# Kernel tuning notes

Hardware: AMD Instinct MI355X
Metric: run time of the kernel (lower is better)

The kernel has to match this reference:

```python
"""Hybrid bidirectional encoder layer (DEPTH layers, parallel head groups).

Per layer (sandwich RMSNorm around every sub-layer, macaron FFN pair):
  h = x + 1/2 * Post1(SwiGLU_1(Pre1(x)))
  h = h + Post2(W_out[ Norm_A(NA(.)) | Norm_B(SG(.)) | Norm_M(MemXAttn(.)) ])
  h = h + 1/2 * Post3(SwiGLU_2(Pre3(h)))
  h = FinalNorm(h)
All three token mixers read the same normalised input through ONE combined
input projection whose columns are partitioned among the head groups:
  A: 2-D neighbourhood attention on the (ROWS x GRID_W) token grid, window
     min(8, ROWS) x 16 clamped at borders, learned per-head 2-D relative bias.
  B: chunked gMLP spatial gating, u * (W_s LN(v) + b), chunks of 128 positions,
     full (bidirectional) 128x128 W_s per group.
  M: cross-attention (4 heads) into 256 memory tokens.
Inputs: x (BATCH, SEQ, D_MODEL), mem (BATCH, 256, D_MODEL), per-layer weights
stacked along a leading DEPTH axis. Output: (BATCH, SEQ, D_MODEL).
"""
import jax, jax.numpy as jnp
from jax import lax

D_MODEL = 2048
BATCH = 4
SEQ = 4096
DEPTH = 1

GRID_W = 64
N_MEM = 256
HEAD_DIM = 128
NA_HEADS = 8
NA_WIN_ROWS = 8
NA_WIN_COLS = 16
SG_GROUPS = 4
SG_CHUNK = 128
MEM_HEADS = 4
D_NA = NA_HEADS * HEAD_DIM
D_SG = SG_GROUPS * HEAD_DIM
D_MEM = MEM_HEADS * HEAD_DIM
D_MIX = D_NA + D_SG + D_MEM
D_IN = 3 * D_NA + 2 * D_SG + D_MEM
D_FF = 5632
EPS = 1e-6
NEG_INF = -1e30


def _rmsnorm(x, g):
    xf = x.astype(jnp.float32)
    y = xf * lax.rsqrt(jnp.mean(xf * xf, axis=-1, keepdims=True) + EPS)
    return (y * g.astype(jnp.float32)).astype(x.dtype)


def _layernorm(x, g, b):
    xf = x.astype(jnp.float32)
    mu = jnp.mean(xf, axis=-1, keepdims=True)
    var = jnp.mean(jnp.square(xf - mu), axis=-1, keepdims=True)
    y = (xf - mu) * lax.rsqrt(var + EPS)
    return (y * g.astype(jnp.float32) + b.astype(jnp.float32)).astype(x.dtype)


def _swiglu(x, w_gate_up, w_down):
    gu = x @ w_gate_up
    g, u = jnp.split(gu, 2, axis=-1)
    return (jax.nn.silu(g) * u) @ w_down


def _neighbourhood_attention(q, k, v, rpb):
    B, T, H, Dh = q.shape
    rows = T // GRID_W
    kh = min(NA_WIN_ROWS, rows)
    qg = q.reshape(B, rows, GRID_W, H, Dh)
    kg = k.reshape(B, rows, GRID_W, H, Dh)
    vg = v.reshape(B, rows, GRID_W, H, Dh)
    r = jnp.arange(rows)
    row_start = jnp.clip(r - kh // 2, 0, rows - kh)
    key_rows = row_start[:, None] + jnp.arange(kh)[None, :]
    k_blk = kg[:, key_rows]
    v_blk = vg[:, key_rows]
    c = jnp.arange(GRID_W)
    col_start = jnp.clip(c - NA_WIN_COLS // 2, 0, GRID_W - NA_WIN_COLS)
    col_in = (c[None, :] >= col_start[:, None]) & (c[None, :] < col_start[:, None] + NA_WIN_COLS)
    dr = key_rows - r[:, None]
    dc = jnp.clip(c[None, :] - c[:, None], -(NA_WIN_COLS - 1), NA_WIN_COLS - 1)
    bias = rpb[:, dr[:, None, :, None] + (NA_WIN_ROWS - 1),
               dc[None, :, None, :] + (NA_WIN_COLS - 1)]
    scale = Dh ** -0.5
    s = jnp.einsum('brqhd,brikhd->bhrqik', qg, k_blk).astype(jnp.float32) * scale
    s = s + bias[None].astype(jnp.float32)
    s = jnp.where(col_in[None, None, None, :, None, :], s, NEG_INF)
    p = jax.nn.softmax(s.reshape(B, H, rows, GRID_W, kh * GRID_W), axis=-1)
    p = p.reshape(B, H, rows, GRID_W, kh, GRID_W).astype(v.dtype)
    o = jnp.einsum('bhrqik,brikhd->brqhd', p, v_blk)
    return o.reshape(B, T, H * Dh)


def _spatial_gating(z, ln_g, ln_b, w_s, b_s):
    B, T, _ = z.shape
    n = T // SG_CHUNK
    u, vv = jnp.split(z, 2, axis=-1)
    vv = vv.reshape(B, n, SG_CHUNK, SG_GROUPS, HEAD_DIM)
    vv = _layernorm(vv, ln_g, ln_b)
    mixed = jnp.einsum('gpq,bnqgc->bnpgc', w_s, vv) + b_s.T[None, None, :, :, None]
    return u * mixed.reshape(B, T, D_SG)


def _memory_attention(q, mem_n, w_mem_kv):
    B, M, _ = mem_n.shape
    kv = mem_n @ w_mem_kv
    km, vm = jnp.split(kv, 2, axis=-1)
    km = km.reshape(B, M, MEM_HEADS, HEAD_DIM)
    vm = vm.reshape(B, M, MEM_HEADS, HEAD_DIM)
    s = jnp.einsum('bthd,bmhd->bhtm', q, km).astype(jnp.float32) * (HEAD_DIM ** -0.5)
    p = jax.nn.softmax(s, axis=-1).astype(vm.dtype)
    o = jnp.einsum('bhtm,bmhd->bthd', p, vm)
    return o.reshape(q.shape[0], q.shape[1], D_MEM)


def _mixer(xn, mem_n, w_in, w_mem_kv, na_rpb, sg_ln_gain, sg_ln_bias, sg_w_spatial,
           sg_b_spatial, out_norm_na, out_norm_sg, out_norm_mem, w_out):
    B, T, _ = xn.shape
    proj = xn @ w_in
    q_na, k_na, v_na, z_sg, q_mem = jnp.split(
        proj, [D_NA, 2 * D_NA, 3 * D_NA, 3 * D_NA + 2 * D_SG], axis=-1)
    shp = (B, T, NA_HEADS, HEAD_DIM)
    y_na = _neighbourhood_attention(q_na.reshape(shp), k_na.reshape(shp), v_na.reshape(shp), na_rpb)
    y_sg = _spatial_gating(jax.nn.gelu(z_sg), sg_ln_gain, sg_ln_bias, sg_w_spatial, sg_b_spatial)
    y_mem = _memory_attention(q_mem.reshape(B, T, MEM_HEADS, HEAD_DIM), mem_n, w_mem_kv)
    y = jnp.concatenate([_rmsnorm(y_na, out_norm_na),
                         _rmsnorm(y_sg, out_norm_sg),
                         _rmsnorm(y_mem, out_norm_mem)], axis=-1)
    return y @ w_out


def setup_inputs(seed: int = 0) -> dict:
    key = jax.random.key(seed)
    ks = jax.random.split(key, 32)
    L = DEPTH

    def nrm(k, shape, scale):
        return jax.random.normal(k, shape, jnp.float32) * scale

    def gain(k, shape):
        return 1.0 + 0.05 * jax.random.normal(k, shape, jnp.float32)

    return {
        "x": nrm(ks[0], (BATCH, SEQ, D_MODEL), 1.0),
        "mem": nrm(ks[1], (BATCH, N_MEM, D_MODEL), 1.0),
        "ffn1_norm_pre": gain(ks[2], (L, D_MODEL)),
        "ffn1_w_gate_up": nrm(ks[3], (L, D_MODEL, 2 * D_FF), D_MODEL ** -0.5),
        "ffn1_w_down": nrm(ks[4], (L, D_FF, D_MODEL), D_FF ** -0.5),
        "ffn1_norm_post": gain(ks[5], (L, D_MODEL)),
        "mix_norm_pre": gain(ks[6], (L, D_MODEL)),
        "mem_norm": gain(ks[7], (L, D_MODEL)),
        "w_in": nrm(ks[8], (L, D_MODEL, D_IN), D_MODEL ** -0.5),
        "w_mem_kv": nrm(ks[9], (L, D_MODEL, 2 * D_MEM), D_MODEL ** -0.5),
        "na_rpb": nrm(ks[10], (L, NA_HEADS, 2 * NA_WIN_ROWS - 1, 2 * NA_WIN_COLS - 1), 0.1),
        "sg_ln_gain": gain(ks[11], (L, SG_GROUPS, HEAD_DIM)),
        "sg_ln_bias": nrm(ks[12], (L, SG_GROUPS, HEAD_DIM), 0.02),
        "sg_w_spatial": nrm(ks[13], (L, SG_GROUPS, SG_CHUNK, SG_CHUNK), SG_CHUNK ** -0.5),
        "sg_b_spatial": nrm(ks[14], (L, SG_GROUPS, SG_CHUNK), 0.02),
        "out_norm_na": gain(ks[15], (L, D_NA)),
        "out_norm_sg": gain(ks[16], (L, D_SG)),
        "out_norm_mem": gain(ks[17], (L, D_MEM)),
        "w_out": nrm(ks[18], (L, D_MIX, D_MODEL), D_MIX ** -0.5),
        "mix_norm_post": gain(ks[19], (L, D_MODEL)),
        "ffn2_norm_pre": gain(ks[20], (L, D_MODEL)),
        "ffn2_w_gate_up": nrm(ks[21], (L, D_MODEL, 2 * D_FF), D_MODEL ** -0.5),
        "ffn2_w_down": nrm(ks[22], (L, D_FF, D_MODEL), D_FF ** -0.5),
        "ffn2_norm_post": gain(ks[23], (L, D_MODEL)),
        "final_norm": gain(ks[24], (L, D_MODEL)),
    }


def reference(x, mem, ffn1_norm_pre, ffn1_w_gate_up, ffn1_w_down, ffn1_norm_post,
              mix_norm_pre, mem_norm, w_in, w_mem_kv, na_rpb, sg_ln_gain, sg_ln_bias,
              sg_w_spatial, sg_b_spatial, out_norm_na, out_norm_sg, out_norm_mem, w_out,
              mix_norm_post, ffn2_norm_pre, ffn2_w_gate_up, ffn2_w_down, ffn2_norm_post,
              final_norm):
    h = x
    for l in range(DEPTH):
        f = _swiglu(_rmsnorm(h, ffn1_norm_pre[l]), ffn1_w_gate_up[l], ffn1_w_down[l])
        h = h + 0.5 * _rmsnorm(f, ffn1_norm_post[l])
        xn = _rmsnorm(h, mix_norm_pre[l])
        mem_n = _rmsnorm(mem, mem_norm[l])
        m = _mixer(xn, mem_n, w_in[l], w_mem_kv[l], na_rpb[l], sg_ln_gain[l], sg_ln_bias[l],
                   sg_w_spatial[l], sg_b_spatial[l], out_norm_na[l], out_norm_sg[l],
                   out_norm_mem[l], w_out[l])
        h = h + _rmsnorm(m, mix_norm_post[l])
        f = _swiglu(_rmsnorm(h, ffn2_norm_pre[l]), ffn2_w_gate_up[l], ffn2_w_down[l])
        h = h + 0.5 * _rmsnorm(f, ffn2_norm_post[l])
        h = _rmsnorm(h, final_norm[l])
    return h
```

## Files before the change

kernel.hip:

```cpp
#include <hip/hip_runtime.h>
#include <hip/hip_cooperative_groups.h>
#include <cstdio>
namespace cg = cooperative_groups;

#ifndef MULTI_LAUNCH
#define MULTI_LAUNCH 0
#endif
#ifndef NAIVE_GEMM
#define NAIVE_GEMM 0
#endif
#ifndef NAIVE_P5
#define NAIVE_P5 0
#endif

#ifndef PROBE_PH
#define PROBE_PH (-1)
#define PROBE_N 0
#endif

#ifndef P5_REP_PRE
#define P5_REP_PRE 1
#define P5_REP_NA 1
#define P5_REP_MEM 1
#define P5_REP_SG 1
#endif
#define LAS __attribute__((address_space(3)))
typedef unsigned short bf16_t;
typedef short bf16x8 __attribute__((ext_vector_type(8)));
typedef float f32x4 __attribute__((ext_vector_type(4)));
typedef unsigned u32x4 __attribute__((ext_vector_type(4)));
typedef unsigned u32x2 __attribute__((ext_vector_type(2)));

constexpr int MTOK = 16384, DM = 2048, DFF = 5632, NGU = 11264, SEQ = 4096;
constexpr int PROJ_LD = 3072, VT_LD = 16384;
constexpr float EPS = 1e-6f;
constexpr float LOG2E = 1.4426950408889634f;
constexpr float QSCALE = 0.08838834764831845f * LOG2E;
constexpr int NPHASE = 12;
constexpr int LDS_BYTES = 156 * 1024;

constexpr size_t WS_WGU1 = 0;
constexpr size_t WS_WD1 = WS_WGU1 + (size_t)NGU * DM * 2;
constexpr size_t WS_WIN = WS_WD1 + (size_t)DM * DFF * 2;
constexpr size_t WS_WMKV = WS_WIN + (size_t)4608 * DM * 2;
constexpr size_t WS_WOUT = WS_WMKV + (size_t)1024 * DM * 2;
constexpr size_t WS_WGU2 = WS_WOUT + (size_t)DM * DM * 2;
constexpr size_t WS_WD2 = WS_WGU2 + (size_t)NGU * DM * 2;
constexpr size_t WS_WSB = WS_WD2 + (size_t)DM * DFF * 2;
constexpr size_t WS_MEMN = WS_WSB + (size_t)4 * 128 * 128 * 2;
constexpr size_t WS_KM = WS_MEMN + (size_t)1024 * DM * 2;
constexpr size_t WS_VMT = WS_KM + (size_t)1024 * 512 * 2;
constexpr size_t WS_XN = WS_VMT + (size_t)512 * 1024 * 2;
constexpr size_t WS_H = WS_XN + (size_t)MTOK * DM * 2;
constexpr size_t WS_PROJ = WS_H;
constexpr size_t WS_VT = WS_H + (size_t)MTOK * PROJ_LD * 2;
constexpr size_t WS_F = WS_H + (size_t)MTOK * DFF * 2;
constexpr size_t WS_END = WS_F + (size_t)MTOK * DM * 2;
static_assert(WS_VT + (size_t)1536 * VT_LD * 2 <= WS_F, "overlay");
constexpr size_t WS_BAR = WS_END;
constexpr size_t WS_RS = WS_BAR + 16384;
constexpr size_t WS_TOTAL = WS_RS + (size_t)MTOK * 4;
static_assert(WS_TOTAL <= (size_t)536870912, "workspace");

__device__ __forceinline__ unsigned pk2(float lo, float hi) { unsigned r; asm("v_cvt_pk_bf16_f32 %0, %1, %2" : "=v"(r) : "v"(lo), "v"(hi)); return r; }
__device__ __forceinline__ float bflo(unsigned u) { return __uint_as_float(u << 16); }
__device__ __forceinline__ float bfhi(unsigned u) { return __uint_as_float(u & 0xffff0000u); }
__device__ __forceinline__ float bf1(bf16_t b) { return __uint_as_float(((unsigned)b) << 16); }
__device__ __forceinline__ float wave_sum(float v) {
#pragma unroll
    for (int o = 1; o < 64; o <<= 1) v += __shfl_xor(v, o);
    return v;
}
__device__ __forceinline__ float fexp2(float x) { return __builtin_amdgcn_exp2f(x); }
__device__ __forceinline__ float frcp(float x) { return __builtin_amdgcn_rcpf(x); }
__device__ __forceinline__ float gelu_tanh(float x) {
    const float t = x * (1.0f + 0.044715f * x * x);
    return x * frcp(1.0f + fexp2(t * (-2.0f * 0.7978845608028654f * LOG2E)));
}
__device__ __forceinline__ float silu_mul(float g, float u) { return g * frcp(1.0f + fexp2(g * (-LOG2E))) * u; }
__device__ __forceinline__ f32x4 mfma16(bf16x8 a, bf16x8 b, f32x4 c) { return __builtin_amdgcn_mfma_f32_16x16x32_bf16(a, b, c, 0, 0, 0); }

struct OutBf {
    bf16_t* base; int ld; int act; float sc;
    __device__ __forceinline__ f32x4 xf(f32x4 v) const {
        v = v * sc;
        if (act) { v.x = gelu_tanh(v.x); v.y = gelu_tanh(v.y); v.z = gelu_tanh(v.z); v.w = gelu_tanh(v.w); }
        return v;
    }
    __device__ __forceinline__ void st4(int row, int col, f32x4 v) const {
        v = xf(v); u32x2 w; w.x = pk2(v.x, v.y); w.y = pk2(v.z, v.w);
        *(u32x2*)(base + (size_t)row * ld + col) = w;
    }
    __device__ __forceinline__ void st8(int row, int col, f32x4 a, f32x4 b) const {
        a = xf(a); b = xf(b); u32x4 w; w.x = pk2(a.x, a.y); w.y = pk2(a.z, a.w); w.z = pk2(b.x, b.y); w.w = pk2(b.z, b.w);
        *(u32x4*)(base + (size_t)row * ld + col) = w;
    }
};
__device__ __forceinline__ OutBf p4_sel(int job, int pm, int pn, bf16_t* proj, bf16_t* vt, bf16_t* km, bf16_t* vmt) {
    OutBf o; o.act = 0; o.sc = 1.0f; o.base = proj; o.ld = PROJ_LD;
    if (job == 0) { if (pn < 4 || pn >= 10) o.sc = QSCALE; else if (pn >= 8) o.act = 1; }
    if (job == 1) { o.base = vt; o.ld = VT_LD; if (pm >= 4) o.act = 1; }
    if (job == 2) { o.base = km; o.ld = 512; }
    if (job == 3) { o.base = vmt; o.ld = 1024; }
    return o;
}

namespace pg8 {
constexpr int BM = 256, BK = 64, HALF = 128, HTB = HALF * BK * 2, STAGE_BYTES = 8 * HTB, NXCD = 8, WGM = 8;
__device__ __forceinline__ int lds_byte(int r, int c) { const int st = (r >> 4) * 2 + (c >> 5), rr = r & 15, cc = c & 31, ob = rr * 64 + cc * 2; return st * 1024 + (ob ^ (((ob >> 9) & 1) << 5)); }
__device__ __forceinline__ void stage_rc(int b, int& R, int& C) { const int st = b / 1024, sb = b % 1024, swz = sb ^ (((sb >> 9) & 1) << 5); R = (st >> 1) * 16 + swz / 64; C = (st & 1) * 32 + (swz % 64) / 2; }
__device__ __forceinline__ int perm32(int rho) { const int n = rho >> 4, i = rho & 15; return 8 * (i >> 2) + 4 * n + (i & 3); }

struct Unit { int pm, pn, job; const bf16_t* A; const bf16_t* B; };
struct GP {
    int K, G, c, mode, ld, nM0, nN0, total;
    bf16_t* out; const bf16_t *A0, *B0, *A1, *B1, *A2, *B2, *A3, *B3; bf16_t *proj, *vt, *km, *vmt; const float* rs;
};
__device__ __forceinline__ bool sched_next(int i, Unit& u, int G, int c, int total, int mode, int nM0, int nN0, const bf16_t* A0, const bf16_t* B0,
                                           const bf16_t* A1, const bf16_t* B1, const bf16_t* A2, const bf16_t* B2, const bf16_t* A3, const bf16_t* B3) {
    const int L = i * G + c; if (L >= total) return false;
    int job = 0, st = 0, nM = nM0, nN = nN0; const bf16_t* pa = A0; const bf16_t* pb = B0;
    if (mode == 2) {
        if (L >= 768) { job = 1; st = 768; nM = 6; nN = 64; pa = A1; pb = B1; }
        if (L >= 1152) { job = 2; st = 1152; nM = 4; nN = 2; pa = A2; pb = B2; }
        if (L >= 1160) { job = 3; st = 1160; nM = 2; nN = 4; pa = A3; pb = B3; }
    }
    int wgid = L - st; const int nwg = nM * nN;
    { const int q = nwg / NXCD, r = nwg % NXCD, xcd = wgid % NXCD, off = wgid / NXCD; wgid = (xcd < r ? xcd * (q + 1) : r * (q + 1) + (xcd - r) * q) + off; }
    const int nig = WGM * nN, gid = wgid / nig, fm = gid * WGM, gsz = (nM - fm) < WGM ? (nM - fm) : WGM;
    u.pm = fm + ((wgid % nig) % gsz); u.pn = (wgid % nig) / gsz; u.job = job; u.A = pa; u.B = pb; return true;
}
__device__ __forceinline__ void epilogue(const f32x4 (&acc)[2][2][4][2], const Unit& u, int wr, int wc, int fr, int fq, int mode, bf16_t* out, int ld, bf16_t* proj, bf16_t* vt, bf16_t* km, bf16_t* vmt, const float* rs) {
    const int row0 = u.pm * BM + wr * 64 + fr, cb = wc * 32 + 8 * fq;
    if (mode == 0) {
#pragma unroll
        for (int ai = 0; ai < 2; ++ai)
#pragma unroll
            for (int m = 0; m < 4; ++m) {
                const float r = rs[row0 + ai * HALF + m * 16];
                const f32x4 g0 = acc[ai][0][m][0] * r, g1 = acc[ai][0][m][1] * r, u0 = acc[ai][1][m][0] * r, u1 = acc[ai][1][m][1] * r;
                u32x4 w;
                w.x = pk2(silu_mul(g0.x, u0.x), silu_mul(g0.y, u0.y)); w.y = pk2(silu_mul(g0.z, u0.z), silu_mul(g0.w, u0.w));
                w.z = pk2(silu_mul(g1.x, u1.x), silu_mul(g1.y, u1.y)); w.w = pk2(silu_mul(g1.z, u1.z), silu_mul(g1.w, u1.w));
                *(u32x4*)(out + (size_t)(row0 + ai * HALF + m * 16) * DFF + u.pn * 128 + cb) = w;
            }
    } else {
        OutBf o; o.base = out; o.ld = ld; o.act = 0; o.sc = 1.0f;
        if (mode == 2) o = p4_sel(u.job, u.pm, u.pn, proj, vt, km, vmt);
        const bool rowsc = (mode == 2 && u.job == 0), colsc = (mode == 2 && u.job == 1);
        f32x4 c0[2], c1[2];
#pragma unroll
        for (int bj = 0; bj < 2; ++bj) { c0[bj] = (f32x4){1.f, 1.f, 1.f, 1.f}; c1[bj] = c0[bj];
            if (colsc) { const float* cp = rs + u.pn * BM + bj * HALF + cb; c0[bj] = *(const f32x4*)cp; c1[bj] = *(const f32x4*)(cp + 4); } }
#pragma unroll
        for (int ai = 0; ai < 2; ++ai)
#pragma unroll
            for (int m = 0; m < 4; ++m) {
                const float r = rowsc ? rs[row0 + ai * HALF + m * 16] : 1.0f;
#pragma unroll
                for (int bj = 0; bj < 2; ++bj)
                    o.st8(row0 + ai * HALF + m * 16, u.pn * BM + bj * HALF + cb, acc[ai][bj][m][0] * c0[bj] * r, acc[ai][bj][m][1] * c1[bj] * r);
            }
    }
}

__device__ __forceinline__ void gemm_phase(LAS unsigned char* lds, const GP p, const int tid) {
    const int K = p.K; const size_t tstep = (size_t)256 * K * 2;
#define SNEXT(i, u) sched_next(i, u, p.G, p.c, p.total, p.mode, p.nM0, p.nN0, p.A0, p.B0, p.A1, p.B1, p.A2, p.B2, p.A3, p.B3)
#define APTR(u) ((const char*)(u).A + (size_t)(u).pm * tstep)
#define BPTR(u) ((const char*)(u).B + (size_t)(u).pn * tstep)
    const int wid = __builtin_amdgcn_readfirstlane(tid >> 6), lane = tid & 63, wr = wid >> 2, wc = wid & 3, fr = lane & 15, fq = lane >> 4;
    const int nt = K / BK;
    unsigned voffA[2], voffB[2];
#pragma unroll
    for (int i = 0; i < 2; ++i) { int R, C; stage_rc(tid * 16 + i * 8192, R, C); const int Rb = (R & ~31) + perm32(R & 31);
        voffA[i] = (unsigned)(R * K + C) * 2u; voffB[i] = (unsigned)(Rb * K + C) * 2u; }
    const size_t kstep = (size_t)(BK * 2);
    const size_t hstep = (size_t)HALF * K * 2;
    const unsigned ldsw = (unsigned)wid * 1024u;
    const int aoff = lds_byte(wr * 64 + fr, fq * 8), boff = lds_byte(wc * 32 + fr, fq * 8);
#define PG8_SA(b, h) (((b) * 2 + (h)) * HTB)
#define PG8_SB(b, h) ((4 + (b) * 2 + (h)) * HTB)
#define PG8_STAGE(bufoff, gbase, voff) do { _Pragma("unroll") for (int _i = 0; _i < 2; ++_i) \
        __builtin_amdgcn_global_load_lds((const unsigned*)((const char*)(gbase) + (voff)[_i]), (LAS unsigned*)(lds + (bufoff) + ldsw + _i * 8192), 16, 0, 0); } while (0)
#define PG8_LDA(dst, b, h) do { _Pragma("unroll") for (int m = 0; m < 4; ++m) _Pragma("unroll") for (int k = 0; k < 2; ++k) dst[m][k] = *(const LAS bf16x8*)(lds + PG8_SA(b, h) + aoff + m * 2048 + k * 1024); } while (0)
#define PG8_LDB(dst, b, h) do { _Pragma("unroll") for (int n = 0; n < 2; ++n) _Pragma("unroll") for (int k = 0; k < 2; ++k) dst[n][k] = *(const LAS bf16x8*)(lds + PG8_SB(b, h) + boff + n * 2048 + k * 1024); } while (0)
#define PG8_MMA(ai, bj, At, Bt) do { __builtin_amdgcn_s_setprio(1); _Pragma("unroll") for (int m = 0; m < 4; ++m) _Pragma("unroll") for (int n = 0; n < 2; ++n) _Pragma("unroll") for (int k = 0; k < 2; ++k) \
        acc[ai][bj][m][n] = __builtin_amdgcn_mfma_f32_16x16x32_bf16(Bt[n][k], At[m][k], acc[ai][bj][m][n], 0, 0, 0); __builtin_amdgcn_s_setprio(0); } while (0)
#define PG8_WAIT_V(n) asm volatile("s_waitcnt vmcnt(" #n ")" ::: "memory")
#define PG8_WAIT_L(n) asm volatile("s_waitcnt lgkmcnt(" #n ")" ::: "memory")
#define PG8_BAR __builtin_amdgcn_s_barrier()
#define PG8_SCHED __builtin_amdgcn_sched_barrier(0)
    Unit cur, nxt; int ui = 0;
    if (!SNEXT(0, cur)) return;
    f32x4 acc[2][2][4][2];
#pragma unroll
    for (int a = 0; a < 2; ++a)
#pragma unroll
        for (int b = 0; b < 2; ++b)
#pragma unroll
            for (int m = 0; m < 4; ++m)
#pragma unroll
                for (int n = 0; n < 2; ++n) acc[a][b][m][n] = (f32x4){0.f, 0.f, 0.f, 0.f};
    bf16x8 At[4][2], B0[2][2], B1[2][2];
    const char* cA = APTR(cur); const char* cB = BPTR(cur);
    PG8_STAGE(PG8_SB(0, 0), cB, voffB); PG8_STAGE(PG8_SB(0, 1), cB + hstep, voffB); PG8_STAGE(PG8_SA(0, 0), cA, voffA); PG8_STAGE(PG8_SA(0, 1), cA + hstep, voffA);
    if (wr == 1) PG8_BAR;
    PG8_WAIT_V(2); PG8_BAR;
    PG8_STAGE(PG8_SB(1, 0), cB + kstep, voffB); PG8_STAGE(PG8_SA(1, 0), cA + kstep, voffA); PG8_STAGE(PG8_SB(1, 1), cB + hstep + kstep, voffB);
    PG8_WAIT_V(6); PG8_BAR;
    for (;;) {
        const bool has_next = SNEXT(ui + 1, nxt);
        const char* nA = has_next ? APTR(nxt) : cA; const char* nB = has_next ? BPTR(nxt) : cB;
        for (int t = 0; t < nt; t += 2) {
            const bool last = (t == nt - 2);
            const char* a1 = cA + (size_t)(t + 1) * kstep;
            const char* a2 = last ? nA : cA + (size_t)(t + 2) * kstep; const char* b2 = last ? nB : cB + (size_t)(t + 2) * kstep;
            const char* a3 = a2 + kstep; const char* b3 = b2 + kstep;
            PG8_LDB(B0, 0, 0); PG8_LDB(B1, 0, 1); PG8_SCHED; PG8_LDA(At, 0, 0); PG8_STAGE(PG8_SA(1, 1), a1 + hstep, voffA);
            PG8_WAIT_V(8); PG8_WAIT_L(0); PG8_BAR; PG8_MMA(0, 0, At, B0); PG8_MMA(0, 1, At, B1); PG8_BAR; PG8_SCHED;
            PG8_LDA(At, 0, 1); PG8_STAGE(PG8_SB(0, 0), b2, voffB); PG8_STAGE(PG8_SB(0, 1), b2 + hstep, voffB); PG8_STAGE(PG8_SA(0, 0), a2, voffA);
            PG8_WAIT_V(8); PG8_WAIT_L(0); PG8_BAR; PG8_MMA(1, 0, At, B0); PG8_MMA(1, 1, At, B1); PG8_BAR; PG8_SCHED;
            PG8_LDB(B0, 1, 0); PG8_LDB(B1, 1, 1); PG8_SCHED; PG8_LDA(At, 1, 0); PG8_STAGE(PG8_SA(0, 1), a2 + hstep, voffA);
            PG8_WAIT_V(8); PG8_WAIT_L(0); PG8_BAR; PG8_MMA(0, 0, At, B0); PG8_MMA(0, 1, At, B1); PG8_BAR; PG8_SCHED;
            PG8_LDA(At, 1, 1); PG8_STAGE(PG8_SB(1, 0), b3, voffB); PG8_STAGE(PG8_SB(1, 1), b3 + hstep, voffB); PG8_STAGE(PG8_SA(1, 0), a3, voffA);
            PG8_WAIT_V(8); PG8_WAIT_L(0); PG8_BAR; PG8_MMA(1, 0, At, B0); PG8_MMA(1, 1, At, B1); PG8_BAR; PG8_SCHED;
        }
        if (wr == 0) PG8_BAR;
        epilogue(acc, cur, wr, wc, fr, fq, p.mode, p.out, p.ld, p.proj, p.vt, p.km, p.vmt, p.rs);
        if (!has_next) break;
#pragma unroll
        for (int a = 0; a < 2; ++a)
#pragma unroll
            for (int b = 0; b < 2; ++b)
#pragma unroll
                for (int m = 0; m < 4; ++m)
#pragma unroll
                    for (int n = 0; n < 2; ++n) acc[a][b][m][n] = (f32x4){0.f, 0.f, 0.f, 0.f};
        cur = nxt; cA = nA; cB = nB; ++ui;
        if (wr == 1) PG8_BAR;
    }
    PG8_WAIT_V(0);
    PG8_BAR;
#undef SNEXT
#undef APTR
#undef BPTR
#undef PG8_SA
#undef PG8_SB
#undef PG8_STAGE
#undef PG8_LDA
#undef PG8_LDB
#undef PG8_MMA
#undef PG8_WAIT_V
#undef PG8_WAIT_L
#undef PG8_BAR
#undef PG8_SCHED
}
}

__device__ __forceinline__ void simple_gemm_job(const bf16_t* A, const bf16_t* Bt, int Mr, int Nc, int K, int job, bf16_t* proj, bf16_t* vt, bf16_t* km, bf16_t* vmt, int mode, bf16_t* out, int ld, int gw, int ngw, int lane) {
    const int fr = lane & 15, fq = lane >> 4, tn = Nc / 64, tiles = (Mr / 64) * tn;
    for (int t = gw; t < tiles; t += ngw) {
        const int row0 = (t / tn) * 64, col0 = (t % tn) * 64;
        f32x4 acc[4][4];
#pragma unroll
        for (int i = 0; i < 4; ++i)
#pragma unroll
            for (int j = 0; j < 4; ++j) acc[i][j] = (f32x4){0.f, 0.f, 0.f, 0.f};
        const bf16_t* ap = A + (size_t)(row0 + fr) * K + fq * 8; const bf16_t* bp = Bt + (size_t)(col0 + fr) * K + fq * 8;
        for (int k = 0; k < K; k += 32) {
            bf16x8 a[4], b[4];
#pragma unroll
            for (int i = 0; i < 4; ++i) { a[i] = *(const bf16x8*)(ap + (size_t)i * 16 * K + k); b[i] = *(const bf16x8*)(bp + (size_t)i * 16 * K + k); }
#pragma unroll
            for (int i = 0; i < 4; ++i)
#pragma unroll
                for (int j = 0; j < 4; ++j) acc[i][j] = mfma16(b[j], a[i], acc[i][j]);
        }
        OutBf o; o.base = out; o.ld = ld; o.act = 0; o.sc = 1.0f; if (mode == 2) o = p4_sel(job, row0 / 256, col0 / 256, proj, vt, km, vmt);
#pragma unroll
        for (int i = 0; i < 4; ++i)
#pragma unroll
            for (int j = 0; j < 4; ++j) o.st4(row0 + i * 16 + fr, col0 + j * 16 + fq * 4, acc[i][j]);
    }
}
__device__ __forceinline__ void simple_gemm_swiglu(const bf16_t* A, const bf16_t* Wt, bf16_t* H, int gw, int ngw, int lane) {
    const int fr = lane & 15, fq = lane >> 4, K = DM, tn = DFF / 32, tiles = (MTOK / 64) * tn;
    for (int t = gw; t < tiles; t += ngw) {
        const int row0 = (t / tn) * 64, h0 = (t % tn) * 32, wrow = 256 * (h0 >> 7) + (h0 & 127);
        f32x4 g[4][2], u[4][2];
#pragma unroll
        for (int i = 0; i < 4; ++i)
#pragma unroll
            for (int j = 0; j < 2; ++j) { g[i][j] = (f32x4){0.f, 0.f, 0.f, 0.f}; u[i][j] = (f32x4){0.f, 0.f, 0.f, 0.f}; }
        const bf16_t* ap = A + (size_t)(row0 + fr) * K + fq * 8; const bf16_t* bp = Wt + (size_t)(wrow + fr) * K + fq * 8;
        for (int k = 0; k < K; k += 32) {
            bf16x8 a[4], bg[2], bu[2];
#pragma unroll
            for (int i = 0; i < 4; ++i) a[i] = *(const bf16x8*)(ap + (size_t)i * 16 * K + k);
#pragma unroll
            for (int j = 0; j < 2; ++j) { bg[j] = *(const bf16x8*)(bp + (size_t)j * 16 * K + k); bu[j] = *(const bf16x8*)(bp + (size_t)(128 + j * 16) * K + k); }
#pragma unroll
            for (int i = 0; i < 4; ++i)
#pragma unroll
                for (int j = 0; j < 2; ++j) { g[i][j] = mfma16(bg[j], a[i], g[i][j]); u[i][j] = mfma16(bu[j], a[i], u[i][j]); }
        }
#pragma unroll
        for (int i = 0; i < 4; ++i)
#pragma unroll
            for (int j = 0; j < 2; ++j) {
                u32x2 w; w.x = pk2(silu_mul(g[i][j].x, u[i][j].x), silu_mul(g[i][j].y, u[i][j].y)); w.y = pk2(silu_mul(g[i][j].z, u[i][j].z), silu_mul(g[i][j].w, u[i][j].w));
                *(u32x2*)(H + (size_t)(row0 + i * 16 + fr) * DFF + h0 + j * 16 + fq * 4) = w;
            }
    }
}

__device__ __forceinline__ void transpose_item(const float* W, int K, int N, bf16_t* WT, int kb, int nbd, int src0, LAS float* scr, int lane, const float* gk = nullptr) {
    const int k0 = kb * 64;
    const float* wp = W + (size_t)(k0 + (lane >> 4)) * N + src0 + (lane & 15) * 4;
    f32x4 v[16];
#pragma unroll
    for (int i = 0; i < 16; ++i) v[i] = *(const f32x4*)(wp + (size_t)(4 * i) * N);
#pragma unroll
    for (int i = 0; i < 16; ++i) { if (gk) v[i] = v[i] * gk[k0 + 4 * i + (lane >> 4)];
        LAS float* s = scr + (4 * i + (lane >> 4)) * 65 + (lane & 15) * 4; s[0] = v[i].x; s[1] = v[i].y; s[2] = v[i].z; s[3] = v[i].w; }
    const int c = lane & 7;
#pragma unroll
    for (int jj = 0; jj < 8; ++jj) {
        const int n = (lane >> 3) + 8 * jj; const LAS float* s = scr + (8 * c) * 65 + n;
        u32x4 o; o.x = pk2(s[0], s[65]); o.y = pk2(s[2 * 65], s[3 * 65]); o.z = pk2(s[4 * 65], s[5 * 65]); o.w = pk2(s[6 * 65], s[7 * 65]);
        *(u32x4*)(WT + (size_t)(nbd * 64 + n) * K + k0 + 8 * c) = o;
    }
}
__device__ __forceinline__ int map_gu(int nb) { const int j = nb >> 2, part = nb & 3; return part < 2 ? 128 * j + 64 * part : DFF + 128 * j + 64 * (part - 2); }
__device__ __forceinline__ int map_win(int nb) { const int n = nb * 64; return n < 2048 ? n : n < 2560 ? n + 1024 : n < 3072 ? n + 1536 : n < 4096 ? n - 1024 : n - 512; }

__device__ __forceinline__ void norm_row_bf16(const float* xr, const float* g, bf16_t* o, int lane) {
    f32x4 v[8]; float s = 0.f;
#pragma unroll
    for (int j = 0; j < 8; ++j) { v[j] = *(const f32x4*)(xr + 256 * j + 4 * lane); s += (v[j].x * v[j].x + v[j].y * v[j].y) + (v[j].z * v[j].z + v[j].w * v[j].w); }
    const float rs = rsqrtf(wave_sum(s) * (1.0f / DM) + EPS);
#pragma unroll
    for (int j = 0; j < 8; ++j) { const f32x4 gv = *(const f32x4*)(g + 256 * j + 4 * lane);
        u32x2 w; w.x = pk2(v[j].x * rs * gv.x, v[j].y * rs * gv.y); w.y = pk2(v[j].z * rs * gv.z, v[j].w * rs * gv.w);
        *(u32x2*)(o + 256 * j + 4 * lane) = w; }
}
__device__ __forceinline__ void x_row(const float* xr, bf16_t* h, float* rs_out, int lane) {
    f32x4 v[8]; float s = 0.f;
#pragma unroll
    for (int j = 0; j < 8; ++j) { v[j] = *(const f32x4*)(xr + 256 * j + 4 * lane); s += (v[j].x * v[j].x + v[j].y * v[j].y) + (v[j].z * v[j].z + v[j].w * v[j].w); }
#pragma unroll
    for (int j = 0; j < 8; ++j) { u32x2 w; w.x = pk2(v[j].x, v[j].y); w.y = pk2(v[j].z, v[j].w); *(u32x2*)(h + 256 * j + 4 * lane) = w; }
    const float rs = rsqrtf(wave_sum(s) * (1.0f / DM) + EPS);
    if (lane == 0) *rs_out = rs;
}
template <bool FINAL>
__device__ __forceinline__ void resid_row(const bf16_t* f, bf16_t* h, const float* gpost, float alpha, float* rs_out, const float* gnext, float* fin, int lane) {
    f32x4 v[8], hv[8]; float s = 0.f;
#pragma unroll
    for (int j = 0; j < 8; ++j) { const u32x2 w = *(const u32x2*)(f + 256 * j + 4 * lane); v[j] = (f32x4){bflo(w.x), bfhi(w.x), bflo(w.y), bfhi(w.y)};
        s += (v[j].x * v[j].x + v[j].y * v[j].y) + (v[j].z * v[j].z + v[j].w * v[j].w); }
#pragma unroll
    for (int j = 0; j < 8; ++j) { const u32x2 w = *(const u32x2*)(h + 256 * j + 4 * lane); hv[j] = (f32x4){bflo(w.x), bfhi(w.x), bflo(w.y), bfhi(w.y)}; }
    const float rs = rsqrtf(wave_sum(s) * (1.0f / DM) + EPS) * alpha;
    float s2 = 0.f;
#pragma unroll
    for (int j = 0; j < 8; ++j) { const f32x4 gv = *(const f32x4*)(gpost + 256 * j + 4 * lane);
        v[j] = hv[j] + v[j] * rs * gv; s2 += (v[j].x * v[j].x + v[j].y * v[j].y) + (v[j].z * v[j].z + v[j].w * v[j].w);
        if (!FINAL) { u32x2 hw; hw.x = pk2(v[j].x, v[j].y); hw.y = pk2(v[j].z, v[j].w); *(u32x2*)(h + 256 * j + 4 * lane) = hw; } }
    const float rs2 = rsqrtf(wave_sum(s2) * (1.0f / DM) + EPS);
    if (!FINAL) { if (lane == 0) *rs_out = rs2; }
    else {
#pragma unroll
        for (int j = 0; j < 8; ++j) { const f32x4 gv = *(const f32x4*)(gnext + 256 * j + 4 * lane); *(f32x4*)(fin + 256 * j + 4 * lane) = v[j] * rs2 * gv; } }
}
__device__ __forceinline__ void rescale_row(bf16_t* y, const float* gna, const float* gsg, const float* gmem, int lane) {
    u32x4 w[4]; float ss[4];
#pragma unroll
    for (int j = 0; j < 4; ++j) { w[j] = *(const u32x4*)(y + 512 * j + 8 * lane);
        const float a0 = bflo(w[j].x), a1 = bfhi(w[j].x), a2 = bflo(w[j].y), a3 = bfhi(w[j].y), a4 = bflo(w[j].z), a5 = bfhi(w[j].z), a6 = bflo(w[j].w), a7 = bfhi(w[j].w);
        ss[j] = (a0 * a0 + a1 * a1) + (a2 * a2 + a3 * a3) + (a4 * a4 + a5 * a5) + (a6 * a6 + a7 * a7); }
    const float rna = rsqrtf(wave_sum(ss[0] + ss[1]) * (1.0f / 1024) + EPS), rsg = rsqrtf(wave_sum(ss[2]) * (1.0f / 512) + EPS), rme = rsqrtf(wave_sum(ss[3]) * (1.0f / 512) + EPS);
#pragma unroll
    for (int j = 0; j < 4; ++j) {
        const float* g = (j < 2 ? gna + 512 * j : j == 2 ? gsg : gmem) + 8 * lane; const float r = j < 2 ? rna : j == 2 ? rsg : rme;
        const f32x4 g0 = *(const f32x4*)g, g1 = *(const f32x4*)(g + 4);
        u32x4 o; o.x = pk2(bflo(w[j].x) * r * g0.x, bfhi(w[j].x) * r * g0.y); o.y = pk2(bflo(w[j].y) * r * g0.z, bfhi(w[j].y) * r * g0.w);
        o.z = pk2(bflo(w[j].z) * r * g1.x, bfhi(w[j].z) * r * g1.y); o.w = pk2(bflo(w[j].w) * r * g1.z, bfhi(w[j].w) * r * g1.w);
        *(u32x4*)(y + 512 * j + 8 * lane) = o; }
}

struct Ptrs {
    const float* in[25]; float* out; unsigned char* ws;
};
constexpr int VVT_LD = 136, KSTR = 272, KT_BYTES = 69632, VSTR_NA = 144, VSTR_MEM = 272, RPB_OFF = 143360;
static_assert(KT_BYTES + 512 * VSTR_NA <= RPB_OFF && KT_BYTES + 256 * VSTR_MEM <= RPB_OFF && 512 * VVT_LD * 2 <= RPB_OFF && RPB_OFF + 8 * 465 * 4 <= LDS_BYTES, "P5 LDS map");

template <bool NA>
__device__ __forceinline__ void attn_row(f32x4 (&o)[8], float& m, float& l, const bf16x8 (&qf)[4], const LAS unsigned char* kp, const LAS unsigned char* vp, const int vstr,
                                         const LAS float* br, const int qc, const int kc0  ) {
    bf16x8 kf[2][4];
#pragma unroll
    for (int a = 0; a < 2; ++a)
#pragma unroll
        for (int dc = 0; dc < 4; ++dc) kf[a][dc] = *(const LAS bf16x8*)(kp + a * 16 * KSTR + dc * 64);
    f32x4 s0 = (f32x4){0.f, 0.f, 0.f, 0.f}, s1 = (f32x4){0.f, 0.f, 0.f, 0.f};
#pragma unroll
    for (int dc = 0; dc < 4; ++dc) { s0 = mfma16(kf[0][dc], qf[dc], s0); s1 = mfma16(kf[1][dc], qf[dc], s1); }
    __builtin_amdgcn_sched_barrier(0);
    u32x2 vlo[8], vhi[8];
#pragma unroll
    for (int d = 0; d < 8; ++d) { vlo[d] = *(const LAS u32x2*)(vp + d * 16 * vstr); vhi[d] = *(const LAS u32x2*)(vp + d * 16 * vstr + 32); }
    if (NA) {
        const int cs = min(max(qc - 8, 0), 48);
#pragma unroll
        for (int e = 0; e < 4; ++e) {
            const int k0 = kc0 + e, k1 = kc0 + 16 + e;
            s0[e] = (k0 >= cs && k0 < cs + 16) ? s0[e] + br[min(max(k0 - qc, -15), 15) + 15] : -1.0e30f;
            s1[e] = (k1 >= cs && k1 < cs + 16) ? s1[e] + br[min(max(k1 - qc, -15), 15) + 15] : -1.0e30f;
        }
    }
    float mx = fmaxf(fmaxf(fmaxf(s0.x, s0.y), fmaxf(s0.z, s0.w)), fmaxf(fmaxf(s1.x, s1.y), fmaxf(s1.z, s1.w)));
    mx = fmaxf(mx, __shfl_xor(mx, 16)); mx = fmaxf(mx, __shfl_xor(mx, 32));
    const float mn = fmaxf(m, mx), alpha = fexp2(m - mn); m = mn;
#pragma unroll
    for (int e = 0; e < 4; ++e) { s0[e] = fexp2(s0[e] - mn); s1[e] = fexp2(s1[e] - mn); }
    l = l * alpha + ((s0.x + s0.y) + (s0.z + s0.w)) + ((s1.x + s1.y) + (s1.z + s1.w));
    u32x4 pw; pw.x = pk2(s0.x, s0.y); pw.y = pk2(s0.z, s0.w); pw.z = pk2(s1.x, s1.y); pw.w = pk2(s1.z, s1.w);
    const bf16x8 pb = __builtin_bit_cast(bf16x8, pw);
#pragma unroll
    for (int d = 0; d < 8; ++d) {
        u32x4 vw; vw.x = vlo[d].x; vw.y = vlo[d].y; vw.z = vhi[d].x; vw.w = vhi[d].y;
        o[d] = mfma16(__builtin_bit_cast(bf16x8, vw), pb, o[d] * alpha);
    }
}
__device__ __forceinline__ void attn_init(f32x4 (&o)[8], float& m, float& l) {
#pragma unroll
    for (int d = 0; d < 8; ++d) o[d] = (f32x4){0.f, 0.f, 0.f, 0.f};
    m = -3.0e38f; l = 0.f;
}
__device__ __forceinline__ void attn_finish(const f32x4 (&o)[8], float l, bf16_t* yp) {
    l += __shfl_xor(l, 16); l += __shfl_xor(l, 32);
    const float inv = frcp(l);
#pragma unroll
    for (int d = 0; d < 8; ++d) { u32x2 w; w.x = pk2(o[d].x * inv, o[d].y * inv); w.y = pk2(o[d].z * inv, o[d].w * inv); *(u32x2*)(yp + d * 16) = w; }
}
#define P5_LAUNDER() int tid = tid_in; asm volatile("" : "+v"(tid)); const int lane = tid & 63, fr = lane & 15, fq = lane >> 4
__device__ __forceinline__ void p5_unit(const Ptrs& P, LAS unsigned char* lds, int unit, int tid_in, int wave) {
    const bf16_t* proj = (const bf16_t*)(P.ws + WS_PROJ); const bf16_t* vt = (const bf16_t*)(P.ws + WS_VT);
    const bf16_t* km = (const bf16_t*)(P.ws + WS_KM); const bf16_t* vmt = (const bf16_t*)(P.ws + WS_VMT);
    const bf16_t* wsb = (const bf16_t*)(P.ws + WS_WSB);
    bf16_t* Y = (bf16_t*)P.out;
    const int b = unit >> 6, r = unit & 63, tok0 = b * SEQ + r * 64;
    const int rs = min(max(r - 4, 0), 56);
    LAS float* rpb = (LAS float*)(lds + RPB_OFF);
    LAS bf16_t* vvt = (LAS bf16_t*)lds;
    __syncthreads();
    for (int i = tid_in; i < 8 * 15 * 31; i += 512) rpb[i] = P.in[10][i] * LOG2E;
    for (int rep = 0; rep < P5_REP_PRE; ++rep) {
        P5_LAUNDER(); (void)fr; (void)fq;
        const int g = wave & 3, q = (wave >> 2) * 64 + lane, ctok = b * SEQ + (r >> 1) * 128;
        const bf16_t* vs = vt + (size_t)(1024 + g * 128) * VT_LD + ctok + q;
        float s = 0.f, ss = 0.f;
        LAS bf16_t* vq = vvt + (g * 128) * VVT_LD + q;
#pragma unroll 32
        for (int c = 0; c < 128; ++c) { const bf16_t xb = vs[(size_t)c * VT_LD]; const float x = bf1(xb); s += x; ss += x * x; vq[c * VVT_LD] = xb; }
        const float mu = s * (1.0f / 128), var = fmaxf(ss * (1.0f / 128) - mu * mu, 0.f), rstd = rsqrtf(var + EPS);
        const float* lg = P.in[11] + g * 128; const float* lb = P.in[12] + g * 128;
#pragma unroll 16
        for (int c = 0; c < 128; ++c) { const float x = bf1(vq[c * VVT_LD]); const float yv = (x - mu) * rstd * lg[c] + lb[c];
            vq[c * VVT_LD] = (bf16_t)(pk2(yv, 0.f) & 0xffffu); }
    }
    __syncthreads();
    for (int rep = 0; rep < P5_REP_SG; ++rep) {
        P5_LAUNDER();
        const int g = wave & 3, half = wave >> 2;
#pragma unroll 1
        for (int pb = 0; pb < 2; ++pb) {
            const int pl = half * 32 + pb * 16 + fr, pp = (r & 1) * 64 + pl;
            f32x4 acc[8];
#pragma unroll
            for (int c = 0; c < 8; ++c) acc[c] = (f32x4){0.f, 0.f, 0.f, 0.f};
#pragma unroll
            for (int qc = 0; qc < 4; ++qc) {
                const bf16x8 wf = *(const bf16x8*)(wsb + (size_t)(g * 128 + pp) * 128 + qc * 32 + fq * 8);
#pragma unroll
                for (int c = 0; c < 8; ++c) {
                    const bf16x8 af = *(const LAS bf16x8*)(vvt + (g * 128 + c * 16 + fr) * VVT_LD + qc * 32 + fq * 8);
                    acc[c] = mfma16(af, wf, acc[c]);
                }
            }
            const float bs = P.in[14][g * 128 + pp];
            const bf16_t* up = proj + ((size_t)tok0 + pl) * PROJ_LD + 2048 + g * 128 + fq * 4;
            bf16_t* yp = Y + ((size_t)tok0 + pl) * DM + 1024 + g * 128 + fq * 4;
#pragma unroll
            for (int c = 0; c < 8; ++c) { const u32x2 uw = *(const u32x2*)(up + c * 16);
                u32x2 w; w.x = pk2(bflo(uw.x) * (acc[c].x + bs), bfhi(uw.x) * (acc[c].y + bs)); w.y = pk2(bflo(uw.y) * (acc[c].z + bs), bfhi(uw.y) * (acc[c].w + bs));
                *(u32x2*)(yp + c * 16) = w; }
        }
    }
    for (int rep = 0; rep < P5_REP_NA; ++rep) {
        P5_LAUNDER();
        const int hh = wave & 3, qp = wave >> 2, qbA = 2 * qp, qbB = 2 * qp + 1;
        const int w0A = qp == 0 ? 0 : 24, w0B = qp == 0 ? 8 : 32;
        const unsigned kgo = (unsigned)((tid >> 6) * PROJ_LD + (tid & 63) * 8) * 2u, vgo = (unsigned)((tid >> 3) * VT_LD + (tid & 7) * 8) * 2u;
        const unsigned klo = (unsigned)((((tid >> 4) & 3) * 64 + (tid >> 6)) * KSTR + (tid & 15) * 16), vlo = (unsigned)((tid >> 3) * VSTR_NA + (tid & 7) * 16);
        bf16x8 qfA[4], qfB[4];
        f32x4 oA[8], oB[8]; float mA, lA, mB, lB;
        u32x4 tk[8];
        {   const size_t ktok = (size_t)b * SEQ + rs * 64;
            const char* kg = (const char*)(proj + ktok * PROJ_LD + 1024);
#pragma unroll
            for (int j = 0; j < 8; ++j) tk[j] = *(const u32x4*)(kg + (size_t)j * (8 * PROJ_LD * 2) + kgo); }
#pragma unroll 1
        for (int st = 0; st < 16; ++st) {
            const int hg = st >> 3, i = st & 7, h = hg * 4 + hh;
            if (i == 0) {
                const bf16_t* qa = proj + ((size_t)tok0 + qbA * 16 + fr) * PROJ_LD + h * 128 + fq * 8; const bf16_t* qb_ = qa + (size_t)16 * PROJ_LD;
#pragma unroll
                for (int dc = 0; dc < 4; ++dc) { qfA[dc] = *(const bf16x8*)(qa + dc * 32); qfB[dc] = *(const bf16x8*)(qb_ + dc * 32); }
                attn_init(oA, mA, lA); attn_init(oB, mB, lB);
            }
            {   u32x4 tv[8];
                const char* vg = (const char*)(vt + (size_t)(hg * 512) * VT_LD + (size_t)b * SEQ + (rs + i) * 64);
#pragma unroll
                for (int j = 0; j < 8; ++j) tv[j] = *(const u32x4*)(vg + (size_t)j * (64 * VT_LD * 2) + vgo);
                __syncthreads();
#pragma unroll
                for (int j = 0; j < 8; ++j) *(LAS u32x4*)(lds + klo + j * (8 * KSTR)) = tk[j];
#pragma unroll
                for (int j = 0; j < 8; ++j) *(LAS u32x4*)(lds + KT_BYTES + vlo + j * (64 * VSTR_NA)) = tv[j]; }
            __syncthreads();
            {   const int sn = st < 15 ? st + 1 : 15, hgn = sn >> 3, in_ = sn & 7;
                const char* kg = (const char*)(proj + ((size_t)b * SEQ + (rs + in_) * 64) * PROJ_LD + 1024 + hgn * 512);
#pragma unroll
                for (int j = 0; j < 8; ++j) tk[j] = *(const u32x4*)(kg + (size_t)j * (8 * PROJ_LD * 2) + kgo); }
            __builtin_amdgcn_sched_barrier(0);
            const LAS float* br = rpb + h * 465 + (rs - r + 7 + i) * 31;
            attn_row<true>(oA, mA, lA, qfA, lds + (hh * 64 + w0A + fr) * KSTR + fq * 16, lds + KT_BYTES + (hh * 128 + fr) * VSTR_NA + (w0A + fq * 4) * 2, VSTR_NA, br, qbA * 16 + fr, w0A + fq * 4);
            __builtin_amdgcn_sched_barrier(0);
            attn_row<true>(oB, mB, lB, qfB, lds + (hh * 64 + w0B + fr) * KSTR + fq * 16, lds + KT_BYTES + (hh * 128 + fr) * VSTR_NA + (w0B + fq * 4) * 2, VSTR_NA, br, qbB * 16 + fr, w0B + fq * 4);
            __builtin_amdgcn_sched_barrier(0);
            if (i == 7) {
                attn_finish(oA, lA, Y + ((size_t)tok0 + qbA * 16 + fr) * DM + h * 128 + fq * 4);
                attn_finish(oB, lB, Y + ((size_t)tok0 + qbB * 16 + fr) * DM + h * 128 + fq * 4);
            }
        }
    }
    for (int rep = 0; rep < P5_REP_MEM; ++rep) {
        P5_LAUNDER();
        const int hh = wave & 1, qb = wave >> 1;
        const unsigned kgo = (unsigned)((tid >> 5) * 512 + (tid & 31) * 8) * 2u, vgo = (unsigned)((tid >> 4) * 1024 + (tid & 15) * 8) * 2u;
        const unsigned klo = (unsigned)((((tid >> 4) & 1) * 128 + (tid >> 5)) * KSTR + (tid & 15) * 16), vlo = (unsigned)((tid >> 4) * VSTR_MEM + (tid & 15) * 16);
#pragma unroll 1
        for (int hp = 0; hp < 2; ++hp) {
            const int hm = hp * 2 + hh;
            bf16x8 qf[4];
            { const bf16_t* qa = proj + ((size_t)tok0 + qb * 16 + fr) * PROJ_LD + 2560 + hm * 128 + fq * 8;
#pragma unroll
              for (int dc = 0; dc < 4; ++dc) qf[dc] = *(const bf16x8*)(qa + dc * 32); }
            f32x4 o[8]; float m, l; attn_init(o, m, l);
#pragma unroll 1
            for (int kh = 0; kh < 2; ++kh) {
                const char* kg = (const char*)(km + (size_t)(b * 256 + kh * 128) * 512 + hp * 256); const char* vg = (const char*)(vmt + (size_t)(hp * 256) * 1024 + b * 256 + kh * 128);
                u32x4 tk[8];
#pragma unroll
                for (int j = 0; j < 8; ++j) tk[j] = *(const u32x4*)(kg + (size_t)j * (16 * 512 * 2) + kgo);
                __syncthreads();
#pragma unroll
                for (int j = 0; j < 8; ++j) *(LAS u32x4*)(lds + klo + j * (16 * KSTR)) = tk[j];
                __builtin_amdgcn_sched_barrier(0);
#pragma unroll
                for (int j = 0; j < 8; ++j) tk[j] = *(const u32x4*)(vg + (size_t)j * (32 * 1024 * 2) + vgo);
#pragma unroll
                for (int j = 0; j < 8; ++j) *(LAS u32x4*)(lds + KT_BYTES + vlo + j * (32 * VSTR_MEM)) = tk[j];
                __syncthreads();
#pragma unroll 1
                for (int rr = 0; rr < 4; ++rr)
                    attn_row<false>(o, m, l, qf, lds + (hh * 128 + rr * 32 + fr) * KSTR + fq * 16, lds + KT_BYTES + (hh * 128 + fr) * VSTR_MEM + (rr * 32 + fq * 4) * 2, VSTR_MEM, rpb, 0, 0);
            }
            attn_finish(o, l, Y + ((size_t)tok0 + qb * 16 + fr) * DM + 1536 + hm * 128 + fq * 4);
        }
    }
    __builtin_amdgcn_fence(__ATOMIC_RELEASE, "workgroup"); __syncthreads(); __builtin_amdgcn_fence(__ATOMIC_ACQUIRE, "workgroup");
    P5_LAUNDER(); (void)fr; (void)fq;
    for (int t = wave; t < 64; t += 8) rescale_row(Y + ((size_t)tok0 + t) * DM, P.in[15], P.in[16], P.in[17], lane);
}

__device__ __forceinline__ void naive_p5(const Ptrs& P, int gw, int ngw, int lane) {
    const bf16_t* proj = (const bf16_t*)(P.ws + WS_PROJ); const bf16_t* vt = (const bf16_t*)(P.ws + WS_VT);
    const bf16_t* km = (const bf16_t*)(P.ws + WS_KM); const bf16_t* vmt = (const bf16_t*)(P.ws + WS_VMT);
    bf16_t* Y = (bf16_t*)(P.ws + WS_XN);
    for (int task = gw; task < MTOK * 16; task += ngw) {
        const int t = task >> 4, sub = task & 15, b = t / SEQ, pos = t % SEQ;
        if (sub < 12) {
            const bool na = sub < 8; const int h = na ? sub : sub - 8;
            const unsigned qw = *(const unsigned*)(proj + (size_t)t * PROJ_LD + (na ? 0 : 2560) + h * 128 + 2 * lane);
            const float q0 = bflo(qw), q1 = bfhi(qw);
            const int r = pos >> 6, c = pos & 63, rs = min(max(r - 4, 0), 56), cs = min(max(c - 8, 0), 48);
            float m = -3.0e38f, l = 0.f, o0 = 0.f, o1 = 0.f;
            const int nk = na ? 128 : 256;
            for (int kk = 0; kk < nk; ++kk) {
                float bias = 0.f; size_t koff, voff;
                if (na) { const int kr = rs + (kk >> 4), kc = cs + (kk & 15), kt = b * SEQ + kr * 64 + kc;
                    koff = (size_t)kt * PROJ_LD + 1024 + h * 128 + 2 * lane; voff = (size_t)(h * 128 + 2 * lane) * VT_LD + kt;
                    bias = P.in[10][(h * 15 + (kr - r + 7)) * 31 + min(max(kc - c, -15), 15) + 15] * LOG2E;
                } else { koff = (size_t)(b * 256 + kk) * 512 + h * 128 + 2 * lane; voff = (size_t)(h * 128 + 2 * lane) * 1024 + b * 256 + kk; }
                const unsigned kw = *(const unsigned*)((na ? proj : km) + koff);
                const float s = wave_sum(q0 * bflo(kw) + q1 * bfhi(kw)) + bias;
                const bf16_t* vb = na ? vt : vmt; const int vl = na ? VT_LD : 1024;
                const float v0 = bf1(vb[voff]), v1 = bf1(vb[voff + vl]);
                const float mn = fmaxf(m, s), al = fexp2(m - mn), p = fexp2(s - mn); m = mn;
                l = l * al + p; o0 = o0 * al + p * v0; o1 = o1 * al + p * v1;
            }
            const float inv = 1.0f / l;
            *(unsigned*)(Y + (size_t)t * DM + (na ? 0 : 1536) + h * 128 + 2 * lane) = pk2(o0 * inv, o1 * inv);
        } else {
            const int g = sub - 12, p = pos & 127, ctok = t - p;
            float a0 = 0.f, a1 = 0.f;
            const float lg0 = P.in[11][g * 128 + 2 * lane], lg1 = P.in[11][g * 128 + 2 * lane + 1], lb0 = P.in[12][g * 128 + 2 * lane], lb1 = P.in[12][g * 128 + 2 * lane + 1];
            for (int q = 0; q < 128; ++q) {
                const float x0 = bf1(vt[(size_t)(1024 + g * 128 + 2 * lane) * VT_LD + ctok + q]), x1 = bf1(vt[(size_t)(1024 + g * 128 + 2 * lane + 1) * VT_LD + ctok + q]);
                const float mu = wave_sum(x0 + x1) * (1.0f / 128), d0 = x0 - mu, d1 = x1 - mu;
                const float rstd = rsqrtf(wave_sum(d0 * d0 + d1 * d1) * (1.0f / 128) + EPS);
                const float w = P.in[13][(size_t)(g * 128 + p) * 128 + q];
                a0 += w * (d0 * rstd * lg0 + lb0); a1 += w * (d1 * rstd * lg1 + lb1);
            }
            const float bs = P.in[14][g * 128 + p];
            const unsigned uw = *(const unsigned*)(proj + (size_t)t * PROJ_LD + 2048 + g * 128 + 2 * lane);
            *(unsigned*)(Y + (size_t)t * DM + 1024 + g * 128 + 2 * lane) = pk2(bflo(uw) * (a0 + bs), bfhi(uw) * (a1 + bs));
        }
    }
}

#define XB_TMO      128
#define XB_XCNT(j)  (256  + 64 * (j))
#define XB_XSUB(j)  (1280 + 64 * (j))
#define XB_XGEN(j)  (2304 + 64 * (j))
#define XB_TOP      3328
#define XB_TOPGEN   3392
#define XCD_BAR_WORDS 3456
#define XB_SPIN_CAP (1u << 18)
__device__ __forceinline__ unsigned xb_ld(unsigned* p)              { return __hip_atomic_load(p, __ATOMIC_RELAXED, __HIP_MEMORY_SCOPE_AGENT); }
__device__ __forceinline__ unsigned xb_add(unsigned* p, unsigned v) { return __hip_atomic_fetch_add(p, v, __ATOMIC_RELAXED, __HIP_MEMORY_SCOPE_AGENT); }
__device__ __forceinline__ unsigned xb_xcc_id() { return (unsigned)__builtin_amdgcn_s_getreg((3 << 11) | 20) & 0xFu; }
#define XB_SPIN(cond, bar) do { unsigned _sp = 0; while (cond) { __builtin_amdgcn_s_sleep(1); \
    if ((++_sp & 255u) == 0u) { if (xb_ld(&(bar)[XB_TMO])) break; if (_sp > XB_SPIN_CAP) { atomicAdd(&(bar)[XB_TMO], 1u); break; } } } } while (0)
struct XcdBarrier { unsigned* bar; unsigned x; volatile LAS unsigned* st; };
__device__ __forceinline__ XcdBarrier xcd_barrier_post(unsigned* bar, volatile LAS unsigned* st) {
    XcdBarrier b; b.bar = bar; b.x = xb_xcc_id(); b.st = st;
    if (threadIdx.x == 0) (void)xb_add(&bar[XB_XCNT(b.x)], 1u);
    return b;
}
__device__ __forceinline__ void xcd_barrier_complete(unsigned* bar, unsigned x, unsigned& nloc, unsigned& nx) {
    const unsigned G = gridDim.x * gridDim.y * gridDim.z;
    unsigned sum, cnt, mine, sp = 0u;
    for (;;) {
        sum = 0u; cnt = 0u; mine = 0u;
#pragma unroll
        for (unsigned j = 0; j < 16; ++j) { const unsigned c = xb_ld(&bar[XB_XCNT(j)]); sum += c; cnt += (c > 0u) ? 1u : 0u; mine = (j == x) ? c : mine; }
        if (sum == G) break;
        __builtin_amdgcn_s_sleep(1);
        if ((++sp & 255u) == 0u) { if (xb_ld(&bar[XB_TMO])) break; if (sp > XB_SPIN_CAP) { atomicAdd(&bar[XB_TMO], 1u); break; } }
    }
    nloc = mine > 0u ? mine : 1u; nx = cnt > 0u ? cnt : 1u;
}
__device__ __forceinline__ void xcd_barrier(const XcdBarrier& b) {
    asm volatile("s_waitcnt vmcnt(0)" ::: "memory");
    __syncthreads();
    if (threadIdx.x == 0) {
        unsigned* bar = b.bar;
        __builtin_amdgcn_s_waitcnt(0);
        unsigned nloc = b.st[0], nx = b.st[1];
        if (nloc == 0u) { xcd_barrier_complete(bar, b.x, nloc, nx); b.st[0] = nloc; b.st[1] = nx; }
        const unsigned old = xb_add(&bar[XB_XSUB(b.x)], 1u);
        const unsigned gen = old / nloc;
        if (old + 1u == (gen + 1u) * nloc) {
            __builtin_amdgcn_fence(__ATOMIC_RELEASE, "agent");
            asm volatile("s_waitcnt vmcnt(0)" ::: "memory");
            const unsigned og = xb_add(&bar[XB_TOP], 1u);
            const unsigned tg = og / nx;
            if (og + 1u == (tg + 1u) * nx) xb_add(&bar[XB_TOPGEN], 1u);
            else XB_SPIN(xb_ld(&bar[XB_TOPGEN]) == tg, bar);
            __builtin_amdgcn_fence(__ATOMIC_ACQUIRE, "agent");
            xb_add(&bar[XB_XGEN(b.x)], 1u);
            asm volatile("s_waitcnt vmcnt(0)" ::: "memory");
        } else {
            XB_SPIN(xb_ld(&bar[XB_XGEN(b.x)]) == gen, bar);
            __builtin_amdgcn_fence(__ATOMIC_ACQUIRE, "agent");
            asm volatile("s_waitcnt vmcnt(0)" ::: "memory");
        }
    }
    __syncthreads();
}

struct Args { const float* in[25]; float* out; unsigned char* ws; int ph_lo, ph_hi; };

__global__ void __launch_bounds__(512, 2) fwd_kernel(Args a) {
    extern __shared__ __attribute__((aligned(16))) unsigned char smem[];
    LAS unsigned char* lds = (LAS unsigned char*)smem;
    cg::grid_group grid = cg::this_grid();
    const int wave0 = __builtin_amdgcn_readfirstlane((int)threadIdx.x >> 6);
    const int G = gridDim.x, bid = blockIdx.x, ngw = G * 8;
    Ptrs P;
#pragma unroll
    for (int i = 0; i < 25; ++i) P.in[i] = a.in[i];
    P.out = a.out; P.ws = a.ws;
    unsigned char* ws = a.ws;
    bf16_t* XN = (bf16_t*)(ws + WS_XN)  ; bf16_t* H = (bf16_t*)(ws + WS_H); bf16_t* F = (bf16_t*)(ws + WS_F);
    float* RS = (float*)(ws + WS_RS); bf16_t* Yb = (bf16_t*)a.out;

    int probe_rep = 0;
    const bool multi = (a.ph_hi - a.ph_lo) > 1;
    volatile LAS unsigned* xb_st = (volatile LAS unsigned*)(lds + LDS_BYTES - 16);
    XcdBarrier bar; bar.bar = (unsigned*)(ws + WS_BAR); bar.x = 0; bar.st = xb_st;
    if (multi) { if (threadIdx.x == 0) { xb_st[0] = 0u; xb_st[1] = 0u; } __syncthreads(); bar = xcd_barrier_post((unsigned*)(ws + WS_BAR), xb_st); }
    if (a.ph_hi > 1000) grid.sync();
    if (PROBE_PH == 99) for (int i = 0; i < PROBE_N; ++i) xcd_barrier(bar);
    for (int ph = a.ph_lo; ph < a.ph_hi; ++ph) {
        if (ph == 6 && !NAIVE_P5) continue;
        int tid = wave0 * 64 + (int)__builtin_amdgcn_mbcnt_hi(~0u, __builtin_amdgcn_mbcnt_lo(~0u, 0u)); asm volatile("" : "+v"(tid));
        const int lane = tid & 63, wave = __builtin_amdgcn_readfirstlane(tid >> 6), gw = bid * 8 + wave;
        const bool is_gemm = (ph == 1 || ph == 2 || ph == 4 || ph == 7 || ph == 9 || ph == 10);
        if (is_gemm) {
            pg8::GP p; p.K = DM; p.G = G; p.c = bid; p.mode = 1; p.ld = DM; p.out = F; p.nM0 = 64; p.nN0 = 8; p.total = 512;
            p.proj = (bf16_t*)(ws + WS_PROJ); p.vt = (bf16_t*)(ws + WS_VT); p.km = (bf16_t*)(ws + WS_KM); p.vmt = (bf16_t*)(ws + WS_VMT);
            const bf16_t* win = (const bf16_t*)(ws + WS_WIN); const bf16_t* wmkv = (const bf16_t*)(ws + WS_WMKV); const bf16_t* memn = (const bf16_t*)(ws + WS_MEMN);
            p.rs = RS; p.A0 = XN; p.B0 = (const bf16_t*)(ws + WS_WOUT);
            p.A1 = win + (size_t)3072 * DM; p.B1 = XN; p.A2 = memn; p.B2 = wmkv; p.A3 = wmkv + (size_t)512 * DM; p.B3 = memn;
            if (ph == 1 || ph == 9) { p.B0 = (const bf16_t*)(ws + (ph == 1 ? WS_WGU1 : WS_WGU2)); p.nN0 = 44; p.total = 64 * 44; p.mode = 0; p.out = H; }
            else if (ph == 7) { p.A0 = Yb; }
            else if (ph == 2 || ph == 10) { p.A0 = H; p.B0 = (const bf16_t*)(ws + (ph == 2 ? WS_WD1 : WS_WD2)); p.K = DFF; }
            else if (ph == 4) { p.B0 = win; p.nN0 = 12; p.total = 1168; p.mode = 2; }
#if NAIVE_GEMM
            if (p.mode == 0) simple_gemm_swiglu(p.A0, p.B0, H, gw, ngw, lane);
            else {
                simple_gemm_job(p.A0, p.B0, p.nM0 * 256, p.nN0 * 256, p.K, 0, p.proj, p.vt, p.km, p.vmt, p.mode, p.out, p.ld, gw, ngw, lane);
                if (p.mode == 2) {
                    simple_gemm_job(p.A1, p.B1, 6 * 256, 64 * 256, p.K, 1, p.proj, p.vt, p.km, p.vmt, 2, p.out, p.ld, gw, ngw, lane);
                    simple_gemm_job(p.A2, p.B2, 4 * 256, 2 * 256, p.K, 2, p.proj, p.vt, p.km, p.vmt, 2, p.out, p.ld, gw, ngw, lane);
                    simple_gemm_job(p.A3, p.B3, 2 * 256, 4 * 256, p.K, 3, p.proj, p.vt, p.km, p.vmt, 2, p.out, p.ld, gw, ngw, lane);
                }
            }
#else
            pg8::gemm_phase(lds, p, tid);
#endif
        } else if (ph == 0) {
            LAS float* scr = (LAS float*)(lds + wave * (64 * 65 * 4));
            constexpr int I_GU = 32 * 176, I_D = 88 * 32, I_IN = 32 * 72, I_MKV = 32 * 16, I_OUT = 32 * 32;
            constexpr int NITEMS = 2 * I_GU + 2 * I_D + I_IN + I_MKV + I_OUT;
            for (int it = gw; it < NITEMS; it += ngw) {
                int r = it;
                if (r < I_GU) { const int nb = r % 176; transpose_item(P.in[3], DM, NGU, (bf16_t*)(ws + WS_WGU1), r / 176, nb, map_gu(nb), scr, lane, P.in[2]); continue; } r -= I_GU;
                if (r < I_GU) { const int nb = r % 176; transpose_item(P.in[21], DM, NGU, (bf16_t*)(ws + WS_WGU2), r / 176, nb, map_gu(nb), scr, lane, P.in[20]); continue; } r -= I_GU;
                if (r < I_D) { const int nb = r % 32; transpose_item(P.in[4], DFF, DM, (bf16_t*)(ws + WS_WD1), r / 32, nb, nb * 64, scr, lane); continue; } r -= I_D;
                if (r < I_D) { const int nb = r % 32; transpose_item(P.in[22], DFF, DM, (bf16_t*)(ws + WS_WD2), r / 32, nb, nb * 64, scr, lane); continue; } r -= I_D;
                if (r < I_IN) { const int nb = r % 72; transpose_item(P.in[8], DM, 4608, (bf16_t*)(ws + WS_WIN), r / 72, nb, map_win(nb), scr, lane, P.in[6]); continue; } r -= I_IN;
                if (r < I_MKV) { const int nb = r % 16; transpose_item(P.in[9], DM, 1024, (bf16_t*)(ws + WS_WMKV), r / 16, nb, nb * 64, scr, lane); continue; } r -= I_MKV;
                { const int nb = r % 32; transpose_item(P.in[18], DM, DM, (bf16_t*)(ws + WS_WOUT), r / 32, nb, nb * 64, scr, lane); }
            }
            for (int i = gw * 64 + lane; i < 4 * 128 * 128 / 2; i += ngw * 64) { const float2 v = *(const float2*)(P.in[13] + 2 * i); ((unsigned*)(ws + WS_WSB))[i] = pk2(v.x, v.y); }
            for (int m = gw; m < MTOK; m += ngw) x_row(P.in[0] + (size_t)m * DM, XN + (size_t)m * DM, RS + m, lane);
            for (int m = gw; m < 1024; m += ngw) norm_row_bf16(P.in[1] + (size_t)m * DM, P.in[7], (bf16_t*)(ws + WS_MEMN) + (size_t)m * DM, lane);
        } else if (ph == 3) {
            for (int m = gw; m < MTOK; m += ngw) resid_row<false>(F + (size_t)m * DM, XN + (size_t)m * DM, P.in[5], 0.5f, RS + m, nullptr, nullptr, lane);
        } else if (ph == 8) {
            for (int m = gw; m < MTOK; m += ngw) resid_row<false>(F + (size_t)m * DM, XN + (size_t)m * DM, P.in[19], 1.0f, RS + m, nullptr, nullptr, lane);
        } else if (ph == 11) {
            for (int m = gw; m < MTOK; m += ngw) resid_row<true>(F + (size_t)m * DM, XN + (size_t)m * DM, P.in[23], 0.5f, nullptr, P.in[24], P.out + (size_t)m * DM, lane);
        } else if (ph == 5) {
#if NAIVE_P5
            naive_p5(P, gw, ngw, lane);
#else
            for (int u = bid; u < 256; u += G) p5_unit(P, lds, u, tid, wave);
#endif
        } else if (ph == 6) {
            for (int m = gw; m < MTOK; m += ngw) rescale_row(XN + (size_t)m * DM, P.in[15], P.in[16], P.in[17], lane);
        }
        if (ph + 1 < a.ph_hi) xcd_barrier(bar);
        if (ph == PROBE_PH && probe_rep < PROBE_N) { ++probe_rep; --ph; }
    }
}

extern "C" void kernel_launch(void* const* d_in, const int* in_sizes, int n_in, void* d_out, int out_size, void* d_ws, size_t ws_size, hipStream_t stream) {
    static int grid = 0;
    if (grid == 0) {
        if (n_in != 25 || out_size != MTOK * DM || ws_size < WS_TOTAL) { fprintf(stderr, "kernel_launch: unexpected problem (n_in %d, out %d, ws %zu < %zu)\n", n_in, out_size, ws_size, (size_t)WS_TOTAL); grid = -1; return; }
        int dev = 0, cus = 0, per_cu = 0;
        (void)hipGetDevice(&dev);
        (void)hipDeviceGetAttribute(&cus, hipDeviceAttributeMultiprocessorCount, dev);
        (void)hipFuncSetAttribute((const void*)fwd_kernel, hipFuncAttributeMaxDynamicSharedMemorySize, LDS_BYTES);
        (void)hipOccupancyMaxActiveBlocksPerMultiprocessor(&per_cu, (const void*)fwd_kernel, 512, LDS_BYTES);
        if (per_cu < 1) { fprintf(stderr, "kernel_launch: occupancy query says %d blocks per CU\n", per_cu); per_cu = 1; }
        grid = cus * 1;
        (void)hipGetLastError();
    }
    if (grid < 0) return;
    Args a{};
    for (int i = 0; i < 25; ++i) a.in[i] = (const float*)d_in[i];
    a.out = (float*)d_out; a.ws = (unsigned char*)d_ws;
#if MULTI_LAUNCH
    for (int ph = 0; ph < NPHASE; ++ph) {
        if (ph == 6 && !NAIVE_P5) continue;
        a.ph_lo = ph; a.ph_hi = ph + 1;
        hipLaunchKernelGGL(fwd_kernel, dim3(grid), dim3(512), LDS_BYTES, stream, a);
    }
#else
    a.ph_lo = 0; a.ph_hi = NPHASE;
    (void)hipMemsetAsync((unsigned char*)d_ws + WS_BAR, 0, 16384, stream);
    void* args[] = {&a};
    hipError_t e = hipLaunchCooperativeKernel((const void*)fwd_kernel, dim3(grid), dim3(512), args, LDS_BYTES, stream);
    if (e != hipSuccess) fprintf(stderr, "cooperative launch failed: %s (grid %d)\n", hipGetErrorString(e), grid);
#endif
}
```

Baseline: 2.623 ms.

## Batch loads before compute in row kernels, prefetch row scales, tweak GEMM grouping

Removes debug/naive code paths and restructures several helpers. Row-wise norm and residual routines now issue all global loads up front behind a scheduling barrier, and norm gains are hoisted out of the per-row loop. The per-row scale used by the GEMM epilogue is prefetched during the last K iteration, the GEMM tile group width drops from 8 to 4, and the mixer phase's unit order is permuted across XCDs. Also adds a bpermute-based wave reduction, multi-row rescale, and batched barrier polling, at the cost of higher register pressure.

```diff
diff --git a/kernel.hip b/kernel.hip
--- a/kernel.hip
+++ b/kernel.hip
@@ -3,33 +3,14 @@
 #include <cstdio>
 namespace cg = cooperative_groups;
 
-#ifndef MULTI_LAUNCH
-#define MULTI_LAUNCH 0
-#endif
-#ifndef NAIVE_GEMM
-#define NAIVE_GEMM 0
-#endif
-#ifndef NAIVE_P5
-#define NAIVE_P5 0
-#endif
-
-#ifndef PROBE_PH
-#define PROBE_PH (-1)
-#define PROBE_N 0
-#endif
-
-#ifndef P5_REP_PRE
-#define P5_REP_PRE 1
-#define P5_REP_NA 1
-#define P5_REP_MEM 1
-#define P5_REP_SG 1
-#endif
 #define LAS __attribute__((address_space(3)))
+#define SCHED_FENCE() __builtin_amdgcn_sched_barrier(0)
 typedef unsigned short bf16_t;
 typedef short bf16x8 __attribute__((ext_vector_type(8)));
 typedef float f32x4 __attribute__((ext_vector_type(4)));
 typedef unsigned u32x4 __attribute__((ext_vector_type(4)));
 typedef unsigned u32x2 __attribute__((ext_vector_type(2)));
+typedef float f32x2 __attribute__((ext_vector_type(2)));
 
 constexpr int MTOK = 16384, DM = 2048, DFF = 5632, NGU = 11264, SEQ = 4096;
 constexpr int PROJ_LD = 3072, VT_LD = 16384;
@@ -66,9 +47,10 @@
 __device__ __forceinline__ float bflo(unsigned u) { return __uint_as_float(u << 16); }
 __device__ __forceinline__ float bfhi(unsigned u) { return __uint_as_float(u & 0xffff0000u); }
 __device__ __forceinline__ float bf1(bf16_t b) { return __uint_as_float(((unsigned)b) << 16); }
-__device__ __forceinline__ float wave_sum(float v) {
-#pragma unroll
-    for (int o = 1; o < 64; o <<= 1) v += __shfl_xor(v, o);
+__device__ __forceinline__ float shfl_xor_l(float v, int lane, int mask) { return __int_as_float(__builtin_amdgcn_ds_bpermute((lane ^ mask) << 2, __float_as_int(v))); }
+__device__ __forceinline__ float wave_sum(float v, int lane) {
+#pragma unroll
+    for (int o = 1; o < 64; o <<= 1) v += shfl_xor_l(v, lane, o);
     return v;
 }
 __device__ __forceinline__ float fexp2(float x) { return __builtin_amdgcn_exp2f(x); }
@@ -106,7 +88,7 @@
 }
 
 namespace pg8 {
-constexpr int BM = 256, BK = 64, HALF = 128, HTB = HALF * BK * 2, STAGE_BYTES = 8 * HTB, NXCD = 8, WGM = 8;
+constexpr int BM = 256, BK = 64, HALF = 128, HTB = HALF * BK * 2, STAGE_BYTES = 8 * HTB, NXCD = 8, WGM = 4;
 __device__ __forceinline__ int lds_byte(int r, int c) { const int st = (r >> 4) * 2 + (c >> 5), rr = r & 15, cc = c & 31, ob = rr * 64 + cc * 2; return st * 1024 + (ob ^ (((ob >> 9) & 1) << 5)); }
 __device__ __forceinline__ void stage_rc(int b, int& R, int& C) { const int st = b / 1024, sb = b % 1024, swz = sb ^ (((sb >> 9) & 1) << 5); R = (st >> 1) * 16 + swz / 64; C = (st & 1) * 32 + (swz % 64) / 2; }
 __device__ __forceinline__ int perm32(int rho) { const int n = rho >> 4, i = rho & 15; return 8 * (i >> 2) + 4 * n + (i & 3); }
@@ -130,14 +112,14 @@
     const int nig = WGM * nN, gid = wgid / nig, fm = gid * WGM, gsz = (nM - fm) < WGM ? (nM - fm) : WGM;
     u.pm = fm + ((wgid % nig) % gsz); u.pn = (wgid % nig) / gsz; u.job = job; u.A = pa; u.B = pb; return true;
 }
-__device__ __forceinline__ void epilogue(const f32x4 (&acc)[2][2][4][2], const Unit& u, int wr, int wc, int fr, int fq, int mode, bf16_t* out, int ld, bf16_t* proj, bf16_t* vt, bf16_t* km, bf16_t* vmt, const float* rs) {
+__device__ __forceinline__ void epilogue(const f32x4 (&acc)[2][2][4][2], const Unit& u, int wr, int wc, int fr, int fq, int mode, bf16_t* out, int ld, bf16_t* proj, bf16_t* vt, bf16_t* km, bf16_t* vmt, const float* rs, const float (&rsv)[2][4]) {
     const int row0 = u.pm * BM + wr * 64 + fr, cb = wc * 32 + 8 * fq;
     if (mode == 0) {
 #pragma unroll
         for (int ai = 0; ai < 2; ++ai)
 #pragma unroll
             for (int m = 0; m < 4; ++m) {
-                const float r = rs[row0 + ai * HALF + m * 16];
+                const float r = rsv[ai][m];
                 const f32x4 g0 = acc[ai][0][m][0] * r, g1 = acc[ai][0][m][1] * r, u0 = acc[ai][1][m][0] * r, u1 = acc[ai][1][m][1] * r;
                 u32x4 w;
                 w.x = pk2(silu_mul(g0.x, u0.x), silu_mul(g0.y, u0.y)); w.y = pk2(silu_mul(g0.z, u0.z), silu_mul(g0.w, u0.w));
@@ -156,7 +138,7 @@
         for (int ai = 0; ai < 2; ++ai)
 #pragma unroll
             for (int m = 0; m < 4; ++m) {
-                const float r = rowsc ? rs[row0 + ai * HALF + m * 16] : 1.0f;
+                const float r = rowsc ? rsv[ai][m] : 1.0f;
 #pragma unroll
                 for (int bj = 0; bj < 2; ++bj)
                     o.st8(row0 + ai * HALF + m * 16, u.pn * BM + bj * HALF + cb, acc[ai][bj][m][0] * c0[bj] * r, acc[ai][bj][m][1] * c1[bj] * r);
@@ -203,6 +185,11 @@
 #pragma unroll
                 for (int n = 0; n < 2; ++n) acc[a][b][m][n] = (f32x4){0.f, 0.f, 0.f, 0.f};
     bf16x8 At[4][2], B0[2][2], B1[2][2];
+    float rsv[2][4];
+#pragma unroll
+    for (int ai = 0; ai < 2; ++ai)
+#pragma unroll
+        for (int m = 0; m < 4; ++m) rsv[ai][m] = 1.0f;
     const char* cA = APTR(cur); const char* cB = BPTR(cur);
     PG8_STAGE(PG8_SB(0, 0), cB, voffB); PG8_STAGE(PG8_SB(0, 1), cB + hstep, voffB); PG8_STAGE(PG8_SA(0, 0), cA, voffA); PG8_STAGE(PG8_SA(0, 1), cA + hstep, voffA);
     if (wr == 1) PG8_BAR;
@@ -214,6 +201,13 @@
         const char* nA = has_next ? APTR(nxt) : cA; const char* nB = has_next ? BPTR(nxt) : cB;
         for (int t = 0; t < nt; t += 2) {
             const bool last = (t == nt - 2);
+            if (last && p.mode != 1) {
+                const float* rp = p.rs + cur.pm * BM + wr * 64 + fr;
+#pragma unroll
+                for (int ai = 0; ai < 2; ++ai)
+#pragma unroll
+                    for (int m = 0; m < 4; ++m) rsv[ai][m] = rp[ai * HALF + m * 16];
+            }
             const char* a1 = cA + (size_t)(t + 1) * kstep;
             const char* a2 = last ? nA : cA + (size_t)(t + 2) * kstep; const char* b2 = last ? nB : cB + (size_t)(t + 2) * kstep;
             const char* a3 = a2 + kstep; const char* b3 = b2 + kstep;
@@ -227,7 +221,7 @@
             PG8_WAIT_V(8); PG8_WAIT_L(0); PG8_BAR; PG8_MMA(1, 0, At, B0); PG8_MMA(1, 1, At, B1); PG8_BAR; PG8_SCHED;
         }
         if (wr == 0) PG8_BAR;
-        epilogue(acc, cur, wr, wc, fr, fq, p.mode, p.out, p.ld, p.proj, p.vt, p.km, p.vmt, p.rs);
+        epilogue(acc, cur, wr, wc, fr, fq, p.mode, p.out, p.ld, p.proj, p.vt, p.km, p.vmt, p.rs, rsv);
         if (!has_next) break;
 #pragma unroll
         for (int a = 0; a < 2; ++a)
@@ -258,69 +252,13 @@
 }
 }
 
-__device__ __forceinline__ void simple_gemm_job(const bf16_t* A, const bf16_t* Bt, int Mr, int Nc, int K, int job, bf16_t* proj, bf16_t* vt, bf16_t* km, bf16_t* vmt, int mode, bf16_t* out, int ld, int gw, int ngw, int lane) {
-    const int fr = lane & 15, fq = lane >> 4, tn = Nc / 64, tiles = (Mr / 64) * tn;
-    for (int t = gw; t < tiles; t += ngw) {
-        const int row0 = (t / tn) * 64, col0 = (t % tn) * 64;
-        f32x4 acc[4][4];
-#pragma unroll
-        for (int i = 0; i < 4; ++i)
-#pragma unroll
-            for (int j = 0; j < 4; ++j) acc[i][j] = (f32x4){0.f, 0.f, 0.f, 0.f};
-        const bf16_t* ap = A + (size_t)(row0 + fr) * K + fq * 8; const bf16_t* bp = Bt + (size_t)(col0 + fr) * K + fq * 8;
-        for (int k = 0; k < K; k += 32) {
-            bf16x8 a[4], b[4];
-#pragma unroll
-            for (int i = 0; i < 4; ++i) { a[i] = *(const bf16x8*)(ap + (size_t)i * 16 * K + k); b[i] = *(const bf16x8*)(bp + (size_t)i * 16 * K + k); }
-#pragma unroll
-            for (int i = 0; i < 4; ++i)
-#pragma unroll
-                for (int j = 0; j < 4; ++j) acc[i][j] = mfma16(b[j], a[i], acc[i][j]);
-        }
-        OutBf o; o.base = out; o.ld = ld; o.act = 0; o.sc = 1.0f; if (mode == 2) o = p4_sel(job, row0 / 256, col0 / 256, proj, vt, km, vmt);
-#pragma unroll
-        for (int i = 0; i < 4; ++i)
-#pragma unroll
-            for (int j = 0; j < 4; ++j) o.st4(row0 + i * 16 + fr, col0 + j * 16 + fq * 4, acc[i][j]);
-    }
-}
-__device__ __forceinline__ void simple_gemm_swiglu(const bf16_t* A, const bf16_t* Wt, bf16_t* H, int gw, int ngw, int lane) {
-    const int fr = lane & 15, fq = lane >> 4, K = DM, tn = DFF / 32, tiles = (MTOK / 64) * tn;
-    for (int t = gw; t < tiles; t += ngw) {
-        const int row0 = (t / tn) * 64, h0 = (t % tn) * 32, wrow = 256 * (h0 >> 7) + (h0 & 127);
-        f32x4 g[4][2], u[4][2];
-#pragma unroll
-        for (int i = 0; i < 4; ++i)
-#pragma unroll
-            for (int j = 0; j < 2; ++j) { g[i][j] = (f32x4){0.f, 0.f, 0.f, 0.f}; u[i][j] = (f32x4){0.f, 0.f, 0.f, 0.f}; }
-        const bf16_t* ap = A + (size_t)(row0 + fr) * K + fq * 8; const bf16_t* bp = Wt + (size_t)(wrow + fr) * K + fq * 8;
-        for (int k = 0; k < K; k += 32) {
-            bf16x8 a[4], bg[2], bu[2];
-#pragma unroll
-            for (int i = 0; i < 4; ++i) a[i] = *(const bf16x8*)(ap + (size_t)i * 16 * K + k);
-#pragma unroll
-            for (int j = 0; j < 2; ++j) { bg[j] = *(const bf16x8*)(bp + (size_t)j * 16 * K + k); bu[j] = *(const bf16x8*)(bp + (size_t)(128 + j * 16) * K + k); }
-#pragma unroll
-            for (int i = 0; i < 4; ++i)
-#pragma unroll
-                for (int j = 0; j < 2; ++j) { g[i][j] = mfma16(bg[j], a[i], g[i][j]); u[i][j] = mfma16(bu[j], a[i], u[i][j]); }
-        }
-#pragma unroll
-        for (int i = 0; i < 4; ++i)
-#pragma unroll
-            for (int j = 0; j < 2; ++j) {
-                u32x2 w; w.x = pk2(silu_mul(g[i][j].x, u[i][j].x), silu_mul(g[i][j].y, u[i][j].y)); w.y = pk2(silu_mul(g[i][j].z, u[i][j].z), silu_mul(g[i][j].w, u[i][j].w));
-                *(u32x2*)(H + (size_t)(row0 + i * 16 + fr) * DFF + h0 + j * 16 + fq * 4) = w;
-            }
-    }
-}
-
 __device__ __forceinline__ void transpose_item(const float* W, int K, int N, bf16_t* WT, int kb, int nbd, int src0, LAS float* scr, int lane, const float* gk = nullptr) {
     const int k0 = kb * 64;
     const float* wp = W + (size_t)(k0 + (lane >> 4)) * N + src0 + (lane & 15) * 4;
     f32x4 v[16];
 #pragma unroll
     for (int i = 0; i < 16; ++i) v[i] = *(const f32x4*)(wp + (size_t)(4 * i) * N);
+    SCHED_FENCE();
 #pragma unroll
     for (int i = 0; i < 16; ++i) { if (gk) v[i] = v[i] * gk[k0 + 4 * i + (lane >> 4)];
         LAS float* s = scr + (4 * i + (lane >> 4)) * 65 + (lane & 15) * 4; s[0] = v[i].x; s[1] = v[i].y; s[2] = v[i].z; s[3] = v[i].w; }
@@ -336,115 +274,201 @@
 __device__ __forceinline__ int map_win(int nb) { const int n = nb * 64; return n < 2048 ? n : n < 2560 ? n + 1024 : n < 3072 ? n + 1536 : n < 4096 ? n - 1024 : n - 512; }
 
 __device__ __forceinline__ void norm_row_bf16(const float* xr, const float* g, bf16_t* o, int lane) {
-    f32x4 v[8]; float s = 0.f;
-#pragma unroll
-    for (int j = 0; j < 8; ++j) { v[j] = *(const f32x4*)(xr + 256 * j + 4 * lane); s += (v[j].x * v[j].x + v[j].y * v[j].y) + (v[j].z * v[j].z + v[j].w * v[j].w); }
-    const float rs = rsqrtf(wave_sum(s) * (1.0f / DM) + EPS);
-#pragma unroll
-    for (int j = 0; j < 8; ++j) { const f32x4 gv = *(const f32x4*)(g + 256 * j + 4 * lane);
-        u32x2 w; w.x = pk2(v[j].x * rs * gv.x, v[j].y * rs * gv.y); w.y = pk2(v[j].z * rs * gv.z, v[j].w * rs * gv.w);
+    f32x4 v[8], gv[8]; float s = 0.f;
+#pragma unroll
+    for (int j = 0; j < 8; ++j) { v[j] = *(const f32x4*)(xr + 256 * j + 4 * lane); gv[j] = *(const f32x4*)(g + 256 * j + 4 * lane); }
+    SCHED_FENCE();
+#pragma unroll
+    for (int j = 0; j < 8; ++j) s += (v[j].x * v[j].x + v[j].y * v[j].y) + (v[j].z * v[j].z + v[j].w * v[j].w);
+    const float rs = rsqrtf(wave_sum(s, lane) * (1.0f / DM) + EPS);
+#pragma unroll
+    for (int j = 0; j < 8; ++j) {
+        u32x2 w; w.x = pk2(v[j].x * rs * gv[j].x, v[j].y * rs * gv[j].y); w.y = pk2(v[j].z * rs * gv[j].z, v[j].w * rs * gv[j].w);
         *(u32x2*)(o + 256 * j + 4 * lane) = w; }
 }
 __device__ __forceinline__ void x_row(const float* xr, bf16_t* h, float* rs_out, int lane) {
     f32x4 v[8]; float s = 0.f;
 #pragma unroll
-    for (int j = 0; j < 8; ++j) { v[j] = *(const f32x4*)(xr + 256 * j + 4 * lane); s += (v[j].x * v[j].x + v[j].y * v[j].y) + (v[j].z * v[j].z + v[j].w * v[j].w); }
-#pragma unroll
-    for (int j = 0; j < 8; ++j) { u32x2 w; w.x = pk2(v[j].x, v[j].y); w.y = pk2(v[j].z, v[j].w); *(u32x2*)(h + 256 * j + 4 * lane) = w; }
-    const float rs = rsqrtf(wave_sum(s) * (1.0f / DM) + EPS);
+    for (int j = 0; j < 8; ++j) v[j] = *(const f32x4*)(xr + 256 * j + 4 * lane);
+    SCHED_FENCE();
+#pragma unroll
+    for (int j = 0; j < 8; ++j) { s += (v[j].x * v[j].x + v[j].y * v[j].y) + (v[j].z * v[j].z + v[j].w * v[j].w);
+        u32x2 w; w.x = pk2(v[j].x, v[j].y); w.y = pk2(v[j].z, v[j].w); *(u32x2*)(h + 256 * j + 4 * lane) = w; }
+    const float rs = rsqrtf(wave_sum(s, lane) * (1.0f / DM) + EPS);
     if (lane == 0) *rs_out = rs;
 }
 template <bool FINAL>
-__device__ __forceinline__ void resid_row(const bf16_t* f, bf16_t* h, const float* gpost, float alpha, float* rs_out, const float* gnext, float* fin, int lane) {
-    f32x4 v[8], hv[8]; float s = 0.f;
-#pragma unroll
-    for (int j = 0; j < 8; ++j) { const u32x2 w = *(const u32x2*)(f + 256 * j + 4 * lane); v[j] = (f32x4){bflo(w.x), bfhi(w.x), bflo(w.y), bfhi(w.y)};
+__device__ __forceinline__ void resid_row(const bf16_t* f, bf16_t* h, const f32x4 (&gp)[8], float alpha, float* rs_out, const f32x4 (&gn)[8], float* fin, int lane) {
+    u32x2 wf[8], wh[8];
+#pragma unroll
+    for (int j = 0; j < 8; ++j) { wf[j] = *(const u32x2*)(f + 256 * j + 4 * lane); wh[j] = *(const u32x2*)(h + 256 * j + 4 * lane); }
+    SCHED_FENCE();
+    f32x4 v[8]; float s = 0.f;
+#pragma unroll
+    for (int j = 0; j < 8; ++j) { v[j] = (f32x4){bflo(wf[j].x), bfhi(wf[j].x), bflo(wf[j].y), bfhi(wf[j].y)};
         s += (v[j].x * v[j].x + v[j].y * v[j].y) + (v[j].z * v[j].z + v[j].w * v[j].w); }
-#pragma unroll
-    for (int j = 0; j < 8; ++j) { const u32x2 w = *(const u32x2*)(h + 256 * j + 4 * lane); hv[j] = (f32x4){bflo(w.x), bfhi(w.x), bflo(w.y), bfhi(w.y)}; }
-    const float rs = rsqrtf(wave_sum(s) * (1.0f / DM) + EPS) * alpha;
+    const float rs = rsqrtf(wave_sum(s, lane) * (1.0f / DM) + EPS) * alpha;
     float s2 = 0.f;
 #pragma unroll
-    for (int j = 0; j < 8; ++j) { const f32x4 gv = *(const f32x4*)(gpost + 256 * j + 4 * lane);
-        v[j] = hv[j] + v[j] * rs * gv; s2 += (v[j].x * v[j].x + v[j].y * v[j].y) + (v[j].z * v[j].z + v[j].w * v[j].w);
+    for (int j = 0; j < 8; ++j) { const f32x4 hv = (f32x4){bflo(wh[j].x), bfhi(wh[j].x), bflo(wh[j].y), bfhi(wh[j].y)};
+        v[j] = hv + v[j] * rs * gp[j]; s2 += (v[j].x * v[j].x + v[j].y * v[j].y) + (v[j].z * v[j].z + v[j].w * v[j].w);
         if (!FINAL) { u32x2 hw; hw.x = pk2(v[j].x, v[j].y); hw.y = pk2(v[j].z, v[j].w); *(u32x2*)(h + 256 * j + 4 * lane) = hw; } }
-    const float rs2 = rsqrtf(wave_sum(s2) * (1.0f / DM) + EPS);
+    const float rs2 = rsqrtf(wave_sum(s2, lane) * (1.0f / DM) + EPS);
     if (!FINAL) { if (lane == 0) *rs_out = rs2; }
     else {
 #pragma unroll
-        for (int j = 0; j < 8; ++j) { const f32x4 gv = *(const f32x4*)(gnext + 256 * j + 4 * lane); *(f32x4*)(fin + 256 * j + 4 * lane) = v[j] * rs2 * gv; } }
-}
-__device__ __forceinline__ void rescale_row(bf16_t* y, const float* gna, const float* gsg, const float* gmem, int lane) {
-    u32x4 w[4]; float ss[4];
-#pragma unroll
-    for (int j = 0; j < 4; ++j) { w[j] = *(const u32x4*)(y + 512 * j + 8 * lane);
-        const float a0 = bflo(w[j].x), a1 = bfhi(w[j].x), a2 = bflo(w[j].y), a3 = bfhi(w[j].y), a4 = bflo(w[j].z), a5 = bfhi(w[j].z), a6 = bflo(w[j].w), a7 = bfhi(w[j].w);
-        ss[j] = (a0 * a0 + a1 * a1) + (a2 * a2 + a3 * a3) + (a4 * a4 + a5 * a5) + (a6 * a6 + a7 * a7); }
-    const float rna = rsqrtf(wave_sum(ss[0] + ss[1]) * (1.0f / 1024) + EPS), rsg = rsqrtf(wave_sum(ss[2]) * (1.0f / 512) + EPS), rme = rsqrtf(wave_sum(ss[3]) * (1.0f / 512) + EPS);
-#pragma unroll
-    for (int j = 0; j < 4; ++j) {
-        const float* g = (j < 2 ? gna + 512 * j : j == 2 ? gsg : gmem) + 8 * lane; const float r = j < 2 ? rna : j == 2 ? rsg : rme;
-        const f32x4 g0 = *(const f32x4*)g, g1 = *(const f32x4*)(g + 4);
-        u32x4 o; o.x = pk2(bflo(w[j].x) * r * g0.x, bfhi(w[j].x) * r * g0.y); o.y = pk2(bflo(w[j].y) * r * g0.z, bfhi(w[j].y) * r * g0.w);
-        o.z = pk2(bflo(w[j].z) * r * g1.x, bfhi(w[j].z) * r * g1.y); o.w = pk2(bflo(w[j].w) * r * g1.z, bfhi(w[j].w) * r * g1.w);
-        *(u32x4*)(y + 512 * j + 8 * lane) = o; }
+        for (int j = 0; j < 8; ++j) *(f32x4*)(fin + 256 * j + 4 * lane) = v[j] * rs2 * gn[j]; }
+}
+template <int NR>
+__device__ __forceinline__ void rescale_rows(bf16_t* y, size_t stride, const float* gna, const float* gsg, const float* gmem, int lane) {
+    u32x4 w[NR][4];
+#pragma unroll
+    for (int i = 0; i < NR; ++i)
+#pragma unroll
+        for (int j = 0; j < 4; ++j) w[i][j] = *(const u32x4*)(y + (size_t)i * stride + 512 * j + 8 * lane);
+    f32x4 g0[4], g1[4];
+#pragma unroll
+    for (int j = 0; j < 4; ++j) { const float* g = (j < 2 ? gna + 512 * j : j == 2 ? gsg : gmem) + 8 * lane; g0[j] = *(const f32x4*)g; g1[j] = *(const f32x4*)(g + 4); }
+    SCHED_FENCE();
+    float sna[NR], ssg[NR], sme[NR];
+#pragma unroll
+    for (int i = 0; i < NR; ++i) {
+        float ss[4];
+#pragma unroll
+        for (int j = 0; j < 4; ++j) { const u32x4 v = w[i][j];
+            const float a0 = bflo(v.x), a1 = bfhi(v.x), a2 = bflo(v.y), a3 = bfhi(v.y), a4 = bflo(v.z), a5 = bfhi(v.z), a6 = bflo(v.w), a7 = bfhi(v.w);
+            ss[j] = (a0 * a0 + a1 * a1) + (a2 * a2 + a3 * a3) + (a4 * a4 + a5 * a5) + (a6 * a6 + a7 * a7); }
+        sna[i] = ss[0] + ss[1]; ssg[i] = ss[2]; sme[i] = ss[3];
+    }
+#pragma unroll
+    for (int o = 1; o < 64; o <<= 1)
+#pragma unroll
+        for (int i = 0; i < NR; ++i) { sna[i] += shfl_xor_l(sna[i], lane, o); ssg[i] += shfl_xor_l(ssg[i], lane, o); sme[i] += shfl_xor_l(sme[i], lane, o); }
+#pragma unroll
+    for (int i = 0; i < NR; ++i) {
+        const float rna = rsqrtf(sna[i] * (1.0f / 1024) + EPS), rsg = rsqrtf(ssg[i] * (1.0f / 512) + EPS), rme = rsqrtf(sme[i] * (1.0f / 512) + EPS);
+#pragma unroll
+        for (int j = 0; j < 4; ++j) { const float r = j < 2 ? rna : j == 2 ? rsg : rme; const u32x4 v = w[i][j];
+            u32x4 o; o.x = pk2(bflo(v.x) * r * g0[j].x, bfhi(v.x) * r * g0[j].y); o.y = pk2(bflo(v.y) * r * g0[j].z, bfhi(v.y) * r * g0[j].w);
+            o.z = pk2(bflo(v.z) * r * g1[j].x, bfhi(v.z) * r * g1[j].y); o.w = pk2(bflo(v.w) * r * g1[j].z, bfhi(v.w) * r * g1[j].w);
+            *(u32x4*)(y + (size_t)i * stride + 512 * j + 8 * lane) = o; }
+    }
 }
 
 struct Ptrs {
     const float* in[25]; float* out; unsigned char* ws;
 };
-constexpr int VVT_LD = 136, KSTR = 272, KT_BYTES = 69632, VSTR_NA = 144, VSTR_MEM = 272, RPB_OFF = 143360;
-static_assert(KT_BYTES + 512 * VSTR_NA <= RPB_OFF && KT_BYTES + 256 * VSTR_MEM <= RPB_OFF && 512 * VVT_LD * 2 <= RPB_OFF && RPB_OFF + 8 * 465 * 4 <= LDS_BYTES, "P5 LDS map");
-
+constexpr int VVT_LD = 136, RPB_OFF = 143360;
+static_assert(2 * 256 * 272 <= RPB_OFF && 512 * VVT_LD * 2 + 4096 <= RPB_OFF && RPB_OFF + 8 * 15 * 32 * 4 <= LDS_BYTES - 16, "P5 LDS map");
+
+constexpr int ABUF2 = 256 * 272;
 template <bool NA>
-__device__ __forceinline__ void attn_row(f32x4 (&o)[8], float& m, float& l, const bf16x8 (&qf)[4], const LAS unsigned char* kp, const LAS unsigned char* vp, const int vstr,
-                                         const LAS float* br, const int qc, const int kc0  ) {
-    bf16x8 kf[2][4];
-#pragma unroll
-    for (int a = 0; a < 2; ++a)
-#pragma unroll
-        for (int dc = 0; dc < 4; ++dc) kf[a][dc] = *(const LAS bf16x8*)(kp + a * 16 * KSTR + dc * 64);
-    f32x4 s0 = (f32x4){0.f, 0.f, 0.f, 0.f}, s1 = (f32x4){0.f, 0.f, 0.f, 0.f};
-#pragma unroll
-    for (int dc = 0; dc < 4; ++dc) { s0 = mfma16(kf[0][dc], qf[dc], s0); s1 = mfma16(kf[1][dc], qf[dc], s1); }
-    __builtin_amdgcn_sched_barrier(0);
-    u32x2 vlo[8], vhi[8];
-#pragma unroll
-    for (int d = 0; d < 8; ++d) { vlo[d] = *(const LAS u32x2*)(vp + d * 16 * vstr); vhi[d] = *(const LAS u32x2*)(vp + d * 16 * vstr + 32); }
-    if (NA) {
-        const int cs = min(max(qc - 8, 0), 48);
-#pragma unroll
-        for (int e = 0; e < 4; ++e) {
-            const int k0 = kc0 + e, k1 = kc0 + 16 + e;
-            s0[e] = (k0 >= cs && k0 < cs + 16) ? s0[e] + br[min(max(k0 - qc, -15), 15) + 15] : -1.0e30f;
-            s1[e] = (k1 >= cs && k1 < cs + 16) ? s1[e] + br[min(max(k1 - qc, -15), 15) + 15] : -1.0e30f;
-        }
-    }
-    float mx = fmaxf(fmaxf(fmaxf(s0.x, s0.y), fmaxf(s0.z, s0.w)), fmaxf(fmaxf(s1.x, s1.y), fmaxf(s1.z, s1.w)));
-    mx = fmaxf(mx, __shfl_xor(mx, 16)); mx = fmaxf(mx, __shfl_xor(mx, 32));
-    const float mn = fmaxf(m, mx), alpha = fexp2(m - mn); m = mn;
-#pragma unroll
-    for (int e = 0; e < 4; ++e) { s0[e] = fexp2(s0[e] - mn); s1[e] = fexp2(s1[e] - mn); }
-    l = l * alpha + ((s0.x + s0.y) + (s0.z + s0.w)) + ((s1.x + s1.y) + (s1.z + s1.w));
-    u32x4 pw; pw.x = pk2(s0.x, s0.y); pw.y = pk2(s0.z, s0.w); pw.z = pk2(s1.x, s1.y); pw.w = pk2(s1.z, s1.w);
-    const bf16x8 pb = __builtin_bit_cast(bf16x8, pw);
-#pragma unroll
-    for (int d = 0; d < 8; ++d) {
-        u32x4 vw; vw.x = vlo[d].x; vw.y = vlo[d].y; vw.z = vhi[d].x; vw.w = vhi[d].y;
-        o[d] = mfma16(__builtin_bit_cast(bf16x8, vw), pb, o[d] * alpha);
-    }
-}
-__device__ __forceinline__ void attn_init(f32x4 (&o)[8], float& m, float& l) {
-#pragma unroll
-    for (int d = 0; d < 8; ++d) o[d] = (f32x4){0.f, 0.f, 0.f, 0.f};
-    m = -3.0e38f; l = 0.f;
-}
-__device__ __forceinline__ void attn_finish(const f32x4 (&o)[8], float l, bf16_t* yp) {
-    l += __shfl_xor(l, 16); l += __shfl_xor(l, 32);
-    const float inv = frcp(l);
-#pragma unroll
-    for (int d = 0; d < 8; ++d) { u32x2 w; w.x = pk2(o[d].x * inv, o[d].y * inv); w.y = pk2(o[d].z * inv, o[d].w * inv); *(u32x2*)(yp + d * 16) = w; }
-}
+__device__ __forceinline__ void attn_2phase(const bf16_t* qbase  , const bf16_t* kg0, const size_t kstep, const size_t kld,
+                                            const bf16_t* vg0, const size_t vstep, const size_t vld, const LAS float* rpb, const int brow0, const int w0, const int qc,
+                                            LAS unsigned char* lds, bf16_t* ybase, const int tid, const int lane, const int hh) {
+    constexpr int NSTEP = NA ? 4 : 2, NGRP = NA ? 2 : 4, NHP = NA ? 4 : 2;
+    const int fr = lane & 15, fq = lane >> 4;
+    const unsigned kgo = (unsigned)(((size_t)(tid >> 5) * kld + (tid & 31) * 8) * 2), vgo = (unsigned)(((size_t)(tid >> 4) * vld + (tid & 15) * 8) * 2);
+    const unsigned klo = (unsigned)((((tid >> 4) & 1) * 128 + (tid >> 5)) * 272 + (tid & 15) * 16), vlo = (unsigned)((tid >> 4) * 272 + (tid & 15) * 16);
+    int bidx[8];
+    if (NA) { const int cs = min(max(qc - 8, 0), 48);
+#pragma unroll
+        for (int e = 0; e < 8; ++e) { const int kc = w0 + (e >> 2) * 16 + fq * 4 + (e & 3); bidx[e] = (kc >= cs && kc < cs + 16) ? min(max(kc - qc, -15), 15) + 15 : 31; } }
+    u32x4 t8[8];
+#define A2_LOADK(hp_, s_) do { const char* _g = (const char*)(kg0 + (size_t)(s_) * kstep + (hp_) * 256); _Pragma("unroll") for (int j = 0; j < 8; ++j) t8[j] = *(const u32x4*)(_g + (size_t)j * (16 * kld * 2) + kgo); } while (0)
+#define A2_LOADV(hp_, s_) do { const char* _g = (const char*)(vg0 + (size_t)(hp_) * 256 * vld + (size_t)(s_) * vstep); _Pragma("unroll") for (int j = 0; j < 8; ++j) t8[j] = *(const u32x4*)(_g + (size_t)j * (32 * vld * 2) + vgo); } while (0)
+#define A2_WRITEK(buf_) do { _Pragma("unroll") for (int j = 0; j < 8; ++j) *(LAS u32x4*)((buf_) + klo + j * (16 * 272)) = t8[j]; } while (0)
+#define A2_WRITEV(buf_) do { _Pragma("unroll") for (int j = 0; j < 8; ++j) *(LAS u32x4*)((buf_) + vlo + j * (32 * 272)) = t8[j]; } while (0)
+    A2_LOADK(0, 0);
+    __syncthreads();
+    A2_WRITEK(lds);
+    __syncthreads();
+    int cb = 0;
+#pragma unroll 1
+    for (int hp = 0; hp < NHP; ++hp) {
+        bf16x8 qf[4];
+        { const bf16_t* qa = qbase + (hp * 2 + hh) * 128;
+#pragma unroll
+          for (int dc = 0; dc < 4; ++dc) qf[dc] = *(const bf16x8*)(qa + dc * 32); }
+        __builtin_amdgcn_s_waitcnt(0x0F70);
+        f32x4 sc[8][2];
+#pragma unroll
+        for (int ks = 0; ks < NSTEP; ++ks) {
+            LAS unsigned char* cur = lds + cb * ABUF2; LAS unsigned char* nxt = lds + (cb ^ 1) * ABUF2;
+            if (ks < NSTEP - 1) A2_LOADK(hp, ks + 1); else A2_LOADV(hp, 0);
+            SCHED_FENCE();
+#pragma unroll
+            for (int g = 0; g < NGRP; ++g) {
+                const int gi = ks * NGRP + g, koff = NA ? g * 64 + w0 : g * 32;
+                const LAS unsigned char* kp = cur + (hh * 128 + koff + fr) * 272 + fq * 16;
+                bf16x8 kf[2][4];
+#pragma unroll
+                for (int a = 0; a < 2; ++a)
+#pragma unroll
+                    for (int dc = 0; dc < 4; ++dc) kf[a][dc] = *(const LAS bf16x8*)(kp + a * 16 * 272 + dc * 64);
+                f32x4 s0 = (f32x4){0.f, 0.f, 0.f, 0.f}, s1 = (f32x4){0.f, 0.f, 0.f, 0.f};
+#pragma unroll
+                for (int dc = 0; dc < 4; ++dc) { s0 = mfma16(kf[0][dc], qf[dc], s0); s1 = mfma16(kf[1][dc], qf[dc], s1); }
+                if (NA) { const LAS float* br = rpb + ((hp * 2 + hh) * 15 + brow0 + 2 * ks + g) * 32;
+#pragma unroll
+                    for (int e = 0; e < 4; ++e) { s0[e] += br[bidx[e]]; s1[e] += br[bidx[4 + e]]; } }
+                sc[gi][0] = s0; sc[gi][1] = s1;
+            }
+            SCHED_FENCE();
+            if (ks < NSTEP - 1) A2_WRITEK(nxt); else A2_WRITEV(nxt);
+            __syncthreads(); cb ^= 1;
+        }
+        float mx = -3.0e38f;
+#pragma unroll
+        for (int gi = 0; gi < 8; ++gi)
+#pragma unroll
+            for (int a = 0; a < 2; ++a) mx = fmaxf(mx, fmaxf(fmaxf(sc[gi][a].x, sc[gi][a].y), fmaxf(sc[gi][a].z, sc[gi][a].w)));
+        mx = fmaxf(mx, shfl_xor_l(mx, lane, 16)); mx = fmaxf(mx, shfl_xor_l(mx, lane, 32));
+        float l = 0.f; bf16x8 pb[8];
+#pragma unroll
+        for (int gi = 0; gi < 8; ++gi) {
+            f32x4 p0 = sc[gi][0], p1 = sc[gi][1];
+#pragma unroll
+            for (int e = 0; e < 4; ++e) { p0[e] = fexp2(p0[e] - mx); p1[e] = fexp2(p1[e] - mx); }
+            l += ((p0.x + p0.y) + (p0.z + p0.w)) + ((p1.x + p1.y) + (p1.z + p1.w));
+            u32x4 pw; pw.x = pk2(p0.x, p0.y); pw.y = pk2(p0.z, p0.w); pw.z = pk2(p1.x, p1.y); pw.w = pk2(p1.z, p1.w);
+            pb[gi] = __builtin_bit_cast(bf16x8, pw);
+        }
+        l += shfl_xor_l(l, lane, 16); l += shfl_xor_l(l, lane, 32);
+        f32x4 o[8];
+#pragma unroll
+        for (int d = 0; d < 8; ++d) o[d] = (f32x4){0.f, 0.f, 0.f, 0.f};
+#pragma unroll
+        for (int vs = 0; vs < NSTEP; ++vs) {
+            LAS unsigned char* cur = lds + cb * ABUF2; LAS unsigned char* nxt = lds + (cb ^ 1) * ABUF2;
+            if (vs < NSTEP - 1) A2_LOADV(hp, vs + 1); else if (hp < NHP - 1) A2_LOADK(hp + 1, 0);
+            SCHED_FENCE();
+#pragma unroll
+            for (int g = 0; g < NGRP; ++g) {
+                const int gi = vs * NGRP + g, voff = NA ? g * 64 + w0 : g * 32;
+                const LAS unsigned char* vp = cur + (hh * 128 + fr) * 272 + (voff + fq * 4) * 2;
+#pragma unroll
+                for (int d = 0; d < 8; ++d) {
+                    const u32x2 lo = *(const LAS u32x2*)(vp + d * 16 * 272), hi = *(const LAS u32x2*)(vp + d * 16 * 272 + 32);
+                    u32x4 vw; vw.x = lo.x; vw.y = lo.y; vw.z = hi.x; vw.w = hi.y;
+                    o[d] = mfma16(__builtin_bit_cast(bf16x8, vw), pb[gi], o[d]);
+                }
+            }
+            SCHED_FENCE();
+            if (vs < NSTEP - 1) A2_WRITEV(nxt); else if (hp < NHP - 1) A2_WRITEK(nxt);
+            __syncthreads(); cb ^= 1;
+        }
+        const float inv = frcp(l);
+        bf16_t* yp = ybase + (hp * 2 + hh) * 128;
+#pragma unroll
+        for (int d = 0; d < 8; ++d) { u32x2 w; w.x = pk2(o[d].x * inv, o[d].y * inv); w.y = pk2(o[d].z * inv, o[d].w * inv); *(u32x2*)(yp + d * 16) = w; }
+    }
+#undef A2_LOADK
+#undef A2_LOADV
+#undef A2_WRITEK
+#undef A2_WRITEV
+}
+
 #define P5_LAUNDER() int tid = tid_in; asm volatile("" : "+v"(tid)); const int lane = tid & 63, fr = lane & 15, fq = lane >> 4
 __device__ __forceinline__ void p5_unit(const Ptrs& P, LAS unsigned char* lds, int unit, int tid_in, int wave) {
     const bf16_t* proj = (const bf16_t*)(P.ws + WS_PROJ); const bf16_t* vt = (const bf16_t*)(P.ws + WS_VT);
@@ -456,181 +480,112 @@
     LAS float* rpb = (LAS float*)(lds + RPB_OFF);
     LAS bf16_t* vvt = (LAS bf16_t*)lds;
     __syncthreads();
-    for (int i = tid_in; i < 8 * 15 * 31; i += 512) rpb[i] = P.in[10][i] * LOG2E;
-    for (int rep = 0; rep < P5_REP_PRE; ++rep) {
+    {
+        P5_LAUNDER(); (void)fr; (void)fq; (void)lane;
+        float rv[8];
+#pragma unroll
+        for (int k = 0; k < 8; ++k) { const int i = min(tid + 512 * k, 8 * 15 * 32 - 1), c = i & 31; rv[k] = P.in[10][(i >> 5) * 31 + min(c, 30)]; }
+        SCHED_FENCE();
+#pragma unroll
+        for (int k = 0; k < 8; ++k) { const int i = tid + 512 * k; if (i < 8 * 15 * 32) rpb[i] = (i & 31) < 31 ? rv[k] * LOG2E : -1.0e30f; }
+    }
+    {
         P5_LAUNDER(); (void)fr; (void)fq;
-        const int g = wave & 3, q = (wave >> 2) * 64 + lane, ctok = b * SEQ + (r >> 1) * 128;
-        const bf16_t* vs = vt + (size_t)(1024 + g * 128) * VT_LD + ctok + q;
-        float s = 0.f, ss = 0.f;
-        LAS bf16_t* vq = vvt + (g * 128) * VVT_LD + q;
-#pragma unroll 32
-        for (int c = 0; c < 128; ++c) { const bf16_t xb = vs[(size_t)c * VT_LD]; const float x = bf1(xb); s += x; ss += x * x; vq[c * VVT_LD] = xb; }
-        const float mu = s * (1.0f / 128), var = fmaxf(ss * (1.0f / 128) - mu * mu, 0.f), rstd = rsqrtf(var + EPS);
-        const float* lg = P.in[11] + g * 128; const float* lb = P.in[12] + g * 128;
-#pragma unroll 16
-        for (int c = 0; c < 128; ++c) { const float x = bf1(vq[c * VVT_LD]); const float yv = (x - mu) * rstd * lg[c] + lb[c];
-            vq[c * VVT_LD] = (bf16_t)(pk2(yv, 0.f) & 0xffffu); }
+        const int t = tid >> 4, p = tid & 15, ctok = b * SEQ + (r >> 1) * 128;
+        const char* vg = (const char*)(vt + (size_t)1024 * VT_LD + ctok);
+        const unsigned vgo = (unsigned)(t * VT_LD + p * 8) * 2u;
+        u32x4 d[16];
+#pragma unroll
+        for (int j = 0; j < 16; ++j) d[j] = *(const u32x4*)(vg + (size_t)j * (32 * VT_LD * 2) + vgo);
+        SCHED_FENCE();
+        LAS float* st = (LAS float*)lds;
+        LAS float* st2 = (LAS float*)(lds + 512 * VVT_LD * 2);
+#pragma unroll
+        for (int g = 0; g < 4; ++g) {
+            float sm[8], sq[8];
+#pragma unroll
+            for (int k = 0; k < 8; ++k) { sm[k] = 0.f; sq[k] = 0.f; }
+#pragma unroll
+            for (int jj = 0; jj < 4; ++jj) { const u32x4 w = d[4 * g + jj];
+                const float x0 = bflo(w.x), x1 = bfhi(w.x), x2 = bflo(w.y), x3 = bfhi(w.y), x4 = bflo(w.z), x5 = bfhi(w.z), x6 = bflo(w.w), x7 = bfhi(w.w);
+                sm[0] += x0; sq[0] += x0 * x0; sm[1] += x1; sq[1] += x1 * x1; sm[2] += x2; sq[2] += x2 * x2; sm[3] += x3; sq[3] += x3 * x3;
+                sm[4] += x4; sq[4] += x4 * x4; sm[5] += x5; sq[5] += x5 * x5; sm[6] += x6; sq[6] += x6 * x6; sm[7] += x7; sq[7] += x7 * x7; }
+            LAS f32x4* sp = (LAS f32x4*)(st + ((g * 32 + t) * 128 + p * 8) * 2);
+            sp[0] = (f32x4){sm[0], sq[0], sm[1], sq[1]}; sp[1] = (f32x4){sm[2], sq[2], sm[3], sq[3]}; sp[2] = (f32x4){sm[4], sq[4], sm[5], sq[5]}; sp[3] = (f32x4){sm[6], sq[6], sm[7], sq[7]};
+        }
+        __syncthreads();
+        float lgv[16], lbv[16];
+        { const float* lgp = P.in[11] + t; const float* lbp = P.in[12] + t;
+#pragma unroll
+          for (int j = 0; j < 16; ++j) { lgv[j] = lgp[32 * j]; lbv[j] = lbp[32 * j]; } }
+        SCHED_FENCE();
+        {   const int g = tid >> 7, tok = tid & 127; float a = 0.f, q2 = 0.f;
+#pragma unroll 8
+            for (int tt = 0; tt < 32; ++tt) { const f32x2 v2 = *(const LAS f32x2*)(st + ((g * 32 + tt) * 128 + tok) * 2); a += v2.x; q2 += v2.y; }
+            const float mu = a * (1.0f / 128), var = fmaxf(q2 * (1.0f / 128) - mu * mu, 0.f);
+            *(LAS f32x2*)(st2 + (g * 128 + tok) * 2) = (f32x2){mu, rsqrtf(var + EPS)}; }
+        __syncthreads();
+#pragma unroll
+        for (int g = 0; g < 4; ++g) {
+            const LAS f32x4* mp = (const LAS f32x4*)(st2 + (g * 128 + p * 8) * 2);
+            const f32x4 m01 = mp[0], m23 = mp[1], m45 = mp[2], m67 = mp[3];
+#pragma unroll
+            for (int jj = 0; jj < 4; ++jj) { const u32x4 w = d[4 * g + jj]; const int c = t + 32 * jj;
+                const float lg = lgv[4 * g + jj], lb = lbv[4 * g + jj];
+                u32x4 o;
+                o.x = pk2((bflo(w.x) - m01.x) * m01.y * lg + lb, (bfhi(w.x) - m01.z) * m01.w * lg + lb);
+                o.y = pk2((bflo(w.y) - m23.x) * m23.y * lg + lb, (bfhi(w.y) - m23.z) * m23.w * lg + lb);
+                o.z = pk2((bflo(w.z) - m45.x) * m45.y * lg + lb, (bfhi(w.z) - m45.z) * m45.w * lg + lb);
+                o.w = pk2((bflo(w.w) - m67.x) * m67.y * lg + lb, (bfhi(w.w) - m67.z) * m67.w * lg + lb);
+                *(LAS u32x4*)(vvt + (g * 128 + c) * VVT_LD + p * 8) = o; }
+        }
     }
     __syncthreads();
-    for (int rep = 0; rep < P5_REP_SG; ++rep) {
+    {
         P5_LAUNDER();
         const int g = wave & 3, half = wave >> 2;
 #pragma unroll 1
         for (int pb = 0; pb < 2; ++pb) {
             const int pl = half * 32 + pb * 16 + fr, pp = (r & 1) * 64 + pl;
+            bf16x8 wf[4]; u32x2 uw[8];
+            const bf16_t* up = proj + ((size_t)tok0 + pl) * PROJ_LD + 2048 + g * 128 + fq * 4;
+#pragma unroll
+            for (int qc = 0; qc < 4; ++qc) wf[qc] = *(const bf16x8*)(wsb + (size_t)(g * 128 + pp) * 128 + qc * 32 + fq * 8);
+#pragma unroll
+            for (int c = 0; c < 8; ++c) uw[c] = *(const u32x2*)(up + c * 16);
+            const float bs = P.in[14][g * 128 + pp];
             f32x4 acc[8];
 #pragma unroll
             for (int c = 0; c < 8; ++c) acc[c] = (f32x4){0.f, 0.f, 0.f, 0.f};
 #pragma unroll
-            for (int qc = 0; qc < 4; ++qc) {
-                const bf16x8 wf = *(const bf16x8*)(wsb + (size_t)(g * 128 + pp) * 128 + qc * 32 + fq * 8);
+            for (int qc = 0; qc < 4; ++qc)
 #pragma unroll
                 for (int c = 0; c < 8; ++c) {
                     const bf16x8 af = *(const LAS bf16x8*)(vvt + (g * 128 + c * 16 + fr) * VVT_LD + qc * 32 + fq * 8);
-                    acc[c] = mfma16(af, wf, acc[c]);
+                    acc[c] = mfma16(af, wf[qc], acc[c]);
                 }
-            }
-            const float bs = P.in[14][g * 128 + pp];
-            const bf16_t* up = proj + ((size_t)tok0 + pl) * PROJ_LD + 2048 + g * 128 + fq * 4;
             bf16_t* yp = Y + ((size_t)tok0 + pl) * DM + 1024 + g * 128 + fq * 4;
 #pragma unroll
-            for (int c = 0; c < 8; ++c) { const u32x2 uw = *(const u32x2*)(up + c * 16);
-                u32x2 w; w.x = pk2(bflo(uw.x) * (acc[c].x + bs), bfhi(uw.x) * (acc[c].y + bs)); w.y = pk2(bflo(uw.y) * (acc[c].z + bs), bfhi(uw.y) * (acc[c].w + bs));
+            for (int c = 0; c < 8; ++c) {
+                u32x2 w; w.x = pk2(bflo(uw[c].x) * (acc[c].x + bs), bfhi(uw[c].x) * (acc[c].y + bs)); w.y = pk2(bflo(uw[c].y) * (acc[c].z + bs), bfhi(uw[c].y) * (acc[c].w + bs));
                 *(u32x2*)(yp + c * 16) = w; }
         }
     }
-    for (int rep = 0; rep < P5_REP_NA; ++rep) {
-        P5_LAUNDER();
-        const int hh = wave & 3, qp = wave >> 2, qbA = 2 * qp, qbB = 2 * qp + 1;
-        const int w0A = qp == 0 ? 0 : 24, w0B = qp == 0 ? 8 : 32;
-        const unsigned kgo = (unsigned)((tid >> 6) * PROJ_LD + (tid & 63) * 8) * 2u, vgo = (unsigned)((tid >> 3) * VT_LD + (tid & 7) * 8) * 2u;
-        const unsigned klo = (unsigned)((((tid >> 4) & 3) * 64 + (tid >> 6)) * KSTR + (tid & 15) * 16), vlo = (unsigned)((tid >> 3) * VSTR_NA + (tid & 7) * 16);
-        bf16x8 qfA[4], qfB[4];
-        f32x4 oA[8], oB[8]; float mA, lA, mB, lB;
-        u32x4 tk[8];
-        {   const size_t ktok = (size_t)b * SEQ + rs * 64;
-            const char* kg = (const char*)(proj + ktok * PROJ_LD + 1024);
-#pragma unroll
-            for (int j = 0; j < 8; ++j) tk[j] = *(const u32x4*)(kg + (size_t)j * (8 * PROJ_LD * 2) + kgo); }
-#pragma unroll 1
-        for (int st = 0; st < 16; ++st) {
-            const int hg = st >> 3, i = st & 7, h = hg * 4 + hh;
-            if (i == 0) {
-                const bf16_t* qa = proj + ((size_t)tok0 + qbA * 16 + fr) * PROJ_LD + h * 128 + fq * 8; const bf16_t* qb_ = qa + (size_t)16 * PROJ_LD;
-#pragma unroll
-                for (int dc = 0; dc < 4; ++dc) { qfA[dc] = *(const bf16x8*)(qa + dc * 32); qfB[dc] = *(const bf16x8*)(qb_ + dc * 32); }
-                attn_init(oA, mA, lA); attn_init(oB, mB, lB);
-            }
-            {   u32x4 tv[8];
-                const char* vg = (const char*)(vt + (size_t)(hg * 512) * VT_LD + (size_t)b * SEQ + (rs + i) * 64);
-#pragma unroll
-                for (int j = 0; j < 8; ++j) tv[j] = *(const u32x4*)(vg + (size_t)j * (64 * VT_LD * 2) + vgo);
-                __syncthreads();
-#pragma unroll
-                for (int j = 0; j < 8; ++j) *(LAS u32x4*)(lds + klo + j * (8 * KSTR)) = tk[j];
-#pragma unroll
-                for (int j = 0; j < 8; ++j) *(LAS u32x4*)(lds + KT_BYTES + vlo + j * (64 * VSTR_NA)) = tv[j]; }
-            __syncthreads();
-            {   const int sn = st < 15 ? st + 1 : 15, hgn = sn >> 3, in_ = sn & 7;
-                const char* kg = (const char*)(proj + ((size_t)b * SEQ + (rs + in_) * 64) * PROJ_LD + 1024 + hgn * 512);
-#pragma unroll
-                for (int j = 0; j < 8; ++j) tk[j] = *(const u32x4*)(kg + (size_t)j * (8 * PROJ_LD * 2) + kgo); }
-            __builtin_amdgcn_sched_barrier(0);
-            const LAS float* br = rpb + h * 465 + (rs - r + 7 + i) * 31;
-            attn_row<true>(oA, mA, lA, qfA, lds + (hh * 64 + w0A + fr) * KSTR + fq * 16, lds + KT_BYTES + (hh * 128 + fr) * VSTR_NA + (w0A + fq * 4) * 2, VSTR_NA, br, qbA * 16 + fr, w0A + fq * 4);
-            __builtin_amdgcn_sched_barrier(0);
-            attn_row<true>(oB, mB, lB, qfB, lds + (hh * 64 + w0B + fr) * KSTR + fq * 16, lds + KT_BYTES + (hh * 128 + fr) * VSTR_NA + (w0B + fq * 4) * 2, VSTR_NA, br, qbB * 16 + fr, w0B + fq * 4);
-            __builtin_amdgcn_sched_barrier(0);
-            if (i == 7) {
-                attn_finish(oA, lA, Y + ((size_t)tok0 + qbA * 16 + fr) * DM + h * 128 + fq * 4);
-                attn_finish(oB, lB, Y + ((size_t)tok0 + qbB * 16 + fr) * DM + h * 128 + fq * 4);
-            }
-        }
-    }
-    for (int rep = 0; rep < P5_REP_MEM; ++rep) {
+    {
         P5_LAUNDER();
         const int hh = wave & 1, qb = wave >> 1;
-        const unsigned kgo = (unsigned)((tid >> 5) * 512 + (tid & 31) * 8) * 2u, vgo = (unsigned)((tid >> 4) * 1024 + (tid & 15) * 8) * 2u;
-        const unsigned klo = (unsigned)((((tid >> 4) & 1) * 128 + (tid >> 5)) * KSTR + (tid & 15) * 16), vlo = (unsigned)((tid >> 4) * VSTR_MEM + (tid & 15) * 16);
-#pragma unroll 1
-        for (int hp = 0; hp < 2; ++hp) {
-            const int hm = hp * 2 + hh;
-            bf16x8 qf[4];
-            { const bf16_t* qa = proj + ((size_t)tok0 + qb * 16 + fr) * PROJ_LD + 2560 + hm * 128 + fq * 8;
-#pragma unroll
-              for (int dc = 0; dc < 4; ++dc) qf[dc] = *(const bf16x8*)(qa + dc * 32); }
-            f32x4 o[8]; float m, l; attn_init(o, m, l);
-#pragma unroll 1
-            for (int kh = 0; kh < 2; ++kh) {
-                const char* kg = (const char*)(km + (size_t)(b * 256 + kh * 128) * 512 + hp * 256); const char* vg = (const char*)(vmt + (size_t)(hp * 256) * 1024 + b * 256 + kh * 128);
-                u32x4 tk[8];
-#pragma unroll
-                for (int j = 0; j < 8; ++j) tk[j] = *(const u32x4*)(kg + (size_t)j * (16 * 512 * 2) + kgo);
-                __syncthreads();
-#pragma unroll
-                for (int j = 0; j < 8; ++j) *(LAS u32x4*)(lds + klo + j * (16 * KSTR)) = tk[j];
-                __builtin_amdgcn_sched_barrier(0);
-#pragma unroll
-                for (int j = 0; j < 8; ++j) tk[j] = *(const u32x4*)(vg + (size_t)j * (32 * 1024 * 2) + vgo);
-#pragma unroll
-                for (int j = 0; j < 8; ++j) *(LAS u32x4*)(lds + KT_BYTES + vlo + j * (32 * VSTR_MEM)) = tk[j];
-                __syncthreads();
-#pragma unroll 1
-                for (int rr = 0; rr < 4; ++rr)
-                    attn_row<false>(o, m, l, qf, lds + (hh * 128 + rr * 32 + fr) * KSTR + fq * 16, lds + KT_BYTES + (hh * 128 + fr) * VSTR_MEM + (rr * 32 + fq * 4) * 2, VSTR_MEM, rpb, 0, 0);
-            }
-            attn_finish(o, l, Y + ((size_t)tok0 + qb * 16 + fr) * DM + 1536 + hm * 128 + fq * 4);
-        }
+        const int w0 = qb == 0 ? 0 : qb == 1 ? 8 : qb == 2 ? 24 : 32;
+        const size_t qtok = (size_t)tok0 + qb * 16 + fr;
+        const size_t ktok = (size_t)b * SEQ + rs * 64;
+        attn_2phase<true>(proj + qtok * PROJ_LD + fq * 8, proj + ktok * PROJ_LD + 1024, (size_t)128 * PROJ_LD, (size_t)PROJ_LD,
+                          vt + ktok, (size_t)128, (size_t)VT_LD, rpb, rs - r + 7, w0, qb * 16 + fr, lds, Y + qtok * DM + fq * 4, tid, lane, hh);
+        attn_2phase<false>(proj + qtok * PROJ_LD + 2560 + fq * 8, km + (size_t)(b * 256) * 512, (size_t)128 * 512, (size_t)512,
+                           vmt + b * 256, (size_t)128, (size_t)1024, rpb, 0, 0, 0, lds, Y + qtok * DM + 1536 + fq * 4, tid, lane, hh);
     }
     __builtin_amdgcn_fence(__ATOMIC_RELEASE, "workgroup"); __syncthreads(); __builtin_amdgcn_fence(__ATOMIC_ACQUIRE, "workgroup");
     P5_LAUNDER(); (void)fr; (void)fq;
-    for (int t = wave; t < 64; t += 8) rescale_row(Y + ((size_t)tok0 + t) * DM, P.in[15], P.in[16], P.in[17], lane);
-}
-
-__device__ __forceinline__ void naive_p5(const Ptrs& P, int gw, int ngw, int lane) {
-    const bf16_t* proj = (const bf16_t*)(P.ws + WS_PROJ); const bf16_t* vt = (const bf16_t*)(P.ws + WS_VT);
-    const bf16_t* km = (const bf16_t*)(P.ws + WS_KM); const bf16_t* vmt = (const bf16_t*)(P.ws + WS_VMT);
-    bf16_t* Y = (bf16_t*)(P.ws + WS_XN);
-    for (int task = gw; task < MTOK * 16; task += ngw) {
-        const int t = task >> 4, sub = task & 15, b = t / SEQ, pos = t % SEQ;
-        if (sub < 12) {
-            const bool na = sub < 8; const int h = na ? sub : sub - 8;
-            const unsigned qw = *(const unsigned*)(proj + (size_t)t * PROJ_LD + (na ? 0 : 2560) + h * 128 + 2 * lane);
-            const float q0 = bflo(qw), q1 = bfhi(qw);
-            const int r = pos >> 6, c = pos & 63, rs = min(max(r - 4, 0), 56), cs = min(max(c - 8, 0), 48);
-            float m = -3.0e38f, l = 0.f, o0 = 0.f, o1 = 0.f;
-            const int nk = na ? 128 : 256;
-            for (int kk = 0; kk < nk; ++kk) {
-                float bias = 0.f; size_t koff, voff;
-                if (na) { const int kr = rs + (kk >> 4), kc = cs + (kk & 15), kt = b * SEQ + kr * 64 + kc;
-                    koff = (size_t)kt * PROJ_LD + 1024 + h * 128 + 2 * lane; voff = (size_t)(h * 128 + 2 * lane) * VT_LD + kt;
-                    bias = P.in[10][(h * 15 + (kr - r + 7)) * 31 + min(max(kc - c, -15), 15) + 15] * LOG2E;
-                } else { koff = (size_t)(b * 256 + kk) * 512 + h * 128 + 2 * lane; voff = (size_t)(h * 128 + 2 * lane) * 1024 + b * 256 + kk; }
-                const unsigned kw = *(const unsigned*)((na ? proj : km) + koff);
-                const float s = wave_sum(q0 * bflo(kw) + q1 * bfhi(kw)) + bias;
-                const bf16_t* vb = na ? vt : vmt; const int vl = na ? VT_LD : 1024;
-                const float v0 = bf1(vb[voff]), v1 = bf1(vb[voff + vl]);
-                const float mn = fmaxf(m, s), al = fexp2(m - mn), p = fexp2(s - mn); m = mn;
-                l = l * al + p; o0 = o0 * al + p * v0; o1 = o1 * al + p * v1;
-            }
-            const float inv = 1.0f / l;
-            *(unsigned*)(Y + (size_t)t * DM + (na ? 0 : 1536) + h * 128 + 2 * lane) = pk2(o0 * inv, o1 * inv);
-        } else {
-            const int g = sub - 12, p = pos & 127, ctok = t - p;
-            float a0 = 0.f, a1 = 0.f;
-            const float lg0 = P.in[11][g * 128 + 2 * lane], lg1 = P.in[11][g * 128 + 2 * lane + 1], lb0 = P.in[12][g * 128 + 2 * lane], lb1 = P.in[12][g * 128 + 2 * lane + 1];
-            for (int q = 0; q < 128; ++q) {
-                const float x0 = bf1(vt[(size_t)(1024 + g * 128 + 2 * lane) * VT_LD + ctok + q]), x1 = bf1(vt[(size_t)(1024 + g * 128 + 2 * lane + 1) * VT_LD + ctok + q]);
-                const float mu = wave_sum(x0 + x1) * (1.0f / 128), d0 = x0 - mu, d1 = x1 - mu;
-                const float rstd = rsqrtf(wave_sum(d0 * d0 + d1 * d1) * (1.0f / 128) + EPS);
-                const float w = P.in[13][(size_t)(g * 128 + p) * 128 + q];
-                a0 += w * (d0 * rstd * lg0 + lb0); a1 += w * (d1 * rstd * lg1 + lb1);
-            }
-            const float bs = P.in[14][g * 128 + p];
-            const unsigned uw = *(const unsigned*)(proj + (size_t)t * PROJ_LD + 2048 + g * 128 + 2 * lane);
-            *(unsigned*)(Y + (size_t)t * DM + 1024 + g * 128 + 2 * lane) = pk2(bflo(uw) * (a0 + bs), bfhi(uw) * (a1 + bs));
-        }
-    }
+#pragma unroll 1
+    for (int hb = 0; hb < 2; ++hb) rescale_rows<4>(Y + ((size_t)tok0 + wave * 8 + hb * 4) * DM, (size_t)DM, P.in[15], P.in[16], P.in[17], lane);
 }
 
 #define XB_TMO      128
@@ -657,8 +612,12 @@
     unsigned sum, cnt, mine, sp = 0u;
     for (;;) {
         sum = 0u; cnt = 0u; mine = 0u;
-#pragma unroll
-        for (unsigned j = 0; j < 16; ++j) { const unsigned c = xb_ld(&bar[XB_XCNT(j)]); sum += c; cnt += (c > 0u) ? 1u : 0u; mine = (j == x) ? c : mine; }
+        unsigned cv[16];
+#pragma unroll
+        for (unsigned j = 0; j < 16; ++j) cv[j] = xb_ld(&bar[XB_XCNT(j)]);
+        SCHED_FENCE();
+#pragma unroll
+        for (unsigned j = 0; j < 16; ++j) { const unsigned c = cv[j]; sum += c; cnt += (c > 0u) ? 1u : 0u; mine = (j == x) ? c : mine; }
         if (sum == G) break;
         __builtin_amdgcn_s_sleep(1);
         if ((++sp & 255u) == 0u) { if (xb_ld(&bar[XB_TMO])) break; if (sp > XB_SPIN_CAP) { atomicAdd(&bar[XB_TMO], 1u); break; } }
@@ -710,19 +669,18 @@
     bf16_t* XN = (bf16_t*)(ws + WS_XN)  ; bf16_t* H = (bf16_t*)(ws + WS_H); bf16_t* F = (bf16_t*)(ws + WS_F);
     float* RS = (float*)(ws + WS_RS); bf16_t* Yb = (bf16_t*)a.out;
 
-    int probe_rep = 0;
     const bool multi = (a.ph_hi - a.ph_lo) > 1;
     volatile LAS unsigned* xb_st = (volatile LAS unsigned*)(lds + LDS_BYTES - 16);
     XcdBarrier bar; bar.bar = (unsigned*)(ws + WS_BAR); bar.x = 0; bar.st = xb_st;
     if (multi) { if (threadIdx.x == 0) { xb_st[0] = 0u; xb_st[1] = 0u; } __syncthreads(); bar = xcd_barrier_post((unsigned*)(ws + WS_BAR), xb_st); }
     if (a.ph_hi > 1000) grid.sync();
-    if (PROBE_PH == 99) for (int i = 0; i < PROBE_N; ++i) xcd_barrier(bar);
     for (int ph = a.ph_lo; ph < a.ph_hi; ++ph) {
-        if (ph == 6 && !NAIVE_P5) continue;
-        int tid = wave0 * 64 + (int)__builtin_amdgcn_mbcnt_hi(~0u, __builtin_amdgcn_mbcnt_lo(~0u, 0u)); asm volatile("" : "+v"(tid));
-        const int lane = tid & 63, wave = __builtin_amdgcn_readfirstlane(tid >> 6), gw = bid * 8 + wave;
+        if (ph == 6) continue;
+#define PH_LAUNDER() int tid = wave0 * 64 + (int)__builtin_amdgcn_mbcnt_hi(~0u, __builtin_amdgcn_mbcnt_lo(~0u, 0u)); asm volatile("" : "+v"(tid)); \
+        const int lane = tid & 63, wave = wave0, gw = bid * 8 + wave; (void)lane; (void)gw
         const bool is_gemm = (ph == 1 || ph == 2 || ph == 4 || ph == 7 || ph == 9 || ph == 10);
         if (is_gemm) {
+            PH_LAUNDER();
             pg8::GP p; p.K = DM; p.G = G; p.c = bid; p.mode = 1; p.ld = DM; p.out = F; p.nM0 = 64; p.nN0 = 8; p.total = 512;
             p.proj = (bf16_t*)(ws + WS_PROJ); p.vt = (bf16_t*)(ws + WS_VT); p.km = (bf16_t*)(ws + WS_KM); p.vmt = (bf16_t*)(ws + WS_VMT);
             const bf16_t* win = (const bf16_t*)(ws + WS_WIN); const bf16_t* wmkv = (const bf16_t*)(ws + WS_WMKV); const bf16_t* memn = (const bf16_t*)(ws + WS_MEMN);
@@ -732,20 +690,9 @@
             else if (ph == 7) { p.A0 = Yb; }
             else if (ph == 2 || ph == 10) { p.A0 = H; p.B0 = (const bf16_t*)(ws + (ph == 2 ? WS_WD1 : WS_WD2)); p.K = DFF; }
             else if (ph == 4) { p.B0 = win; p.nN0 = 12; p.total = 1168; p.mode = 2; }
-#if NAIVE_GEMM
-            if (p.mode == 0) simple_gemm_swiglu(p.A0, p.B0, H, gw, ngw, lane);
-            else {
-                simple_gemm_job(p.A0, p.B0, p.nM0 * 256, p.nN0 * 256, p.K, 0, p.proj, p.vt, p.km, p.vmt, p.mode, p.out, p.ld, gw, ngw, lane);
-                if (p.mode == 2) {
-                    simple_gemm_job(p.A1, p.B1, 6 * 256, 64 * 256, p.K, 1, p.proj, p.vt, p.km, p.vmt, 2, p.out, p.ld, gw, ngw, lane);
-                    simple_gemm_job(p.A2, p.B2, 4 * 256, 2 * 256, p.K, 2, p.proj, p.vt, p.km, p.vmt, 2, p.out, p.ld, gw, ngw, lane);
-                    simple_gemm_job(p.A3, p.B3, 2 * 256, 4 * 256, p.K, 3, p.proj, p.vt, p.km, p.vmt, 2, p.out, p.ld, gw, ngw, lane);
-                }
-            }
-#else
             pg8::gemm_phase(lds, p, tid);
-#endif
         } else if (ph == 0) {
+            PH_LAUNDER();
             LAS float* scr = (LAS float*)(lds + wave * (64 * 65 * 4));
             constexpr int I_GU = 32 * 176, I_D = 88 * 32, I_IN = 32 * 72, I_MKV = 32 * 16, I_OUT = 32 * 32;
             constexpr int NITEMS = 2 * I_GU + 2 * I_D + I_IN + I_MKV + I_OUT;
@@ -762,23 +709,21 @@
             for (int i = gw * 64 + lane; i < 4 * 128 * 128 / 2; i += ngw * 64) { const float2 v = *(const float2*)(P.in[13] + 2 * i); ((unsigned*)(ws + WS_WSB))[i] = pk2(v.x, v.y); }
             for (int m = gw; m < MTOK; m += ngw) x_row(P.in[0] + (size_t)m * DM, XN + (size_t)m * DM, RS + m, lane);
             for (int m = gw; m < 1024; m += ngw) norm_row_bf16(P.in[1] + (size_t)m * DM, P.in[7], (bf16_t*)(ws + WS_MEMN) + (size_t)m * DM, lane);
-        } else if (ph == 3) {
-            for (int m = gw; m < MTOK; m += ngw) resid_row<false>(F + (size_t)m * DM, XN + (size_t)m * DM, P.in[5], 0.5f, RS + m, nullptr, nullptr, lane);
-        } else if (ph == 8) {
-            for (int m = gw; m < MTOK; m += ngw) resid_row<false>(F + (size_t)m * DM, XN + (size_t)m * DM, P.in[19], 1.0f, RS + m, nullptr, nullptr, lane);
-        } else if (ph == 11) {
-            for (int m = gw; m < MTOK; m += ngw) resid_row<true>(F + (size_t)m * DM, XN + (size_t)m * DM, P.in[23], 0.5f, nullptr, P.in[24], P.out + (size_t)m * DM, lane);
+        } else if (ph == 3 || ph == 8 || ph == 11) {
+            PH_LAUNDER();
+            const float* gpp = a.in[ph == 3 ? 5 : ph == 8 ? 19 : 23];
+            const float* gnp = a.in[24];
+            f32x4 gp[8], gn[8];
+#pragma unroll
+            for (int j = 0; j < 8; ++j) { gp[j] = *(const f32x4*)(gpp + 256 * j + 4 * lane); gn[j] = *(const f32x4*)(gnp + 256 * j + 4 * lane); }
+            if (ph == 11) { for (int m = gw; m < MTOK; m += ngw) resid_row<true>(F + (size_t)m * DM, XN + (size_t)m * DM, gp, 0.5f, nullptr, gn, P.out + (size_t)m * DM, lane); }
+            else { const float alpha = ph == 3 ? 0.5f : 1.0f;
+                for (int m = gw; m < MTOK; m += ngw) resid_row<false>(F + (size_t)m * DM, XN + (size_t)m * DM, gp, alpha, RS + m, gn, nullptr, lane); }
         } else if (ph == 5) {
-#if NAIVE_P5
-            naive_p5(P, gw, ngw, lane);
-#else
-            for (int u = bid; u < 256; u += G) p5_unit(P, lds, u, tid, wave);
-#endif
-        } else if (ph == 6) {
-            for (int m = gw; m < MTOK; m += ngw) rescale_row(XN + (size_t)m * DM, P.in[15], P.in[16], P.in[17], lane);
+            PH_LAUNDER();
+            for (int u = bid; u < 256; u += G) p5_unit(P, lds, (G == 256) ? ((u & 7) * 32 + (u >> 3)) : u, tid, wave);
         }
         if (ph + 1 < a.ph_hi) xcd_barrier(bar);
-        if (ph == PROBE_PH && probe_rep < PROBE_N) { ++probe_rep; --ph; }
     }
 }
 
@@ -799,17 +744,9 @@
     Args a{};
     for (int i = 0; i < 25; ++i) a.in[i] = (const float*)d_in[i];
     a.out = (float*)d_out; a.ws = (unsigned char*)d_ws;
-#if MULTI_LAUNCH
-    for (int ph = 0; ph < NPHASE; ++ph) {
-        if (ph == 6 && !NAIVE_P5) continue;
-        a.ph_lo = ph; a.ph_hi = ph + 1;
-        hipLaunchKernelGGL(fwd_kernel, dim3(grid), dim3(512), LDS_BYTES, stream, a);
-    }
-#else
     a.ph_lo = 0; a.ph_hi = NPHASE;
     (void)hipMemsetAsync((unsigned char*)d_ws + WS_BAR, 0, 16384, stream);
     void* args[] = {&a};
     hipError_t e = hipLaunchCooperativeKernel((const void*)fwd_kernel, dim3(grid), dim3(512), args, LDS_BYTES, stream);
     if (e != hipSuccess) fprintf(stderr, "cooperative launch failed: %s (grid %d)\n", hipGetErrorString(e), grid);
-#endif
-}
+}
```

After: 2.418 ms. 7.8% less time.
